# Kernel optimization log

Hardware: AMD Instinct MI355X
Metric: run time of the kernel (lower is better)

The kernel has to match this reference:

```python
"""One layer of a bidirectional hybrid encoder trunk with parallel head groups (Hymba-style).

Inputs:
  x : (BATCH, SEQ, D_MODEL) residual stream
  p : (DEPTH, BATCH, SEQ, PLE_DIM) per-layer input embeddings
  plus per-layer parameters stacked along a leading DEPTH axis.
Output: (BATCH, SEQ, D_MODEL).

Per layer:
  h = RMSNorm(x); one combined input projection h @ w_in whose columns are partitioned into
  [MLA q-latent | MLA kv-latent | MLA shared rope key | Hyena (x0, x1, v)];
  group A: multi-head latent attention (low-rank q and kv, decoupled rotary key, QK-norm), bidirectional;
  group B: order-2 Hyena, centred width-3 short conv, bidirectional implicit long filter via FFT;
  per-group output RMSNorm, concatenation over groups, one output projection, residual add;
  RMSNorm -> gated MLP with centred depthwise conv (width 3) -> residual add;
  per-layer embedding: RMSNorm(p[i] @ w_ple) * sigmoid(x @ w_ple_gate) added to the residual.
"""
import math
import jax, jax.numpy as jnp
from jax import lax

D_MODEL = 1024
BATCH = 8
SEQ = 2048
DEPTH = 1

PLE_DIM = 256
EPS = 1e-6
N_HEADS_MLA = 8
QK_NOPE_DIM = 64
QK_ROPE_DIM = 32
QK_HEAD_DIM = QK_NOPE_DIM + QK_ROPE_DIM
V_HEAD_DIM = 64
Q_LORA_RANK = 768
KV_LORA_RANK = 256
MLA_WIDTH = N_HEADS_MLA * V_HEAD_DIM
ROPE_BASE = 10000.0
Q_BLOCK = 128
HYENA_WIDTH = 512
FILTER_EMB_DIM = 33
FILTER_ORDER = 64
DECAY_TARGET = 1e-2
FAST_DECAY_PCT = 0.3
SLOW_DECAY_PCT = 1.5
MIX_WIDTH = MLA_WIDTH + HYENA_WIDTH
IN_PROJ_WIDTH = Q_LORA_RANK + KV_LORA_RANK + QK_ROPE_DIM + 3 * HYENA_WIDTH
D_FF = 2816


def _rmsnorm(x, g):
    xf = x.astype(jnp.float32)
    y = xf * lax.rsqrt(jnp.mean(xf * xf, axis=-1, keepdims=True) + EPS)
    return (y * g.astype(jnp.float32)).astype(x.dtype)


def _dwconv3(x, w, b):
    xp = jnp.pad(x, ((0, 0), (1, 1), (0, 0)))
    return xp[:, :-2] * w[0] + xp[:, 1:-1] * w[1] + xp[:, 2:] * w[2] + b


def _rope(x, cos, sin):
    x1, x2 = jnp.split(x.astype(jnp.float32), 2, axis=-1)
    return jnp.concatenate([x1 * cos - x2 * sin, x2 * cos + x1 * sin], axis=-1).astype(x.dtype)


def _block_attention(q, k, v):
    B, S, H, Dq = q.shape
    nb = S // Q_BLOCK
    qb = q.reshape(B, nb, Q_BLOCK, H, Dq).transpose(1, 0, 2, 3, 4)
    scale = Dq ** -0.5

    def one_block(qi):
        s = jnp.einsum('bqhd,bkhd->bhqk', qi, k, preferred_element_type=jnp.float32) * scale
        w = jax.nn.softmax(s, axis=-1).astype(v.dtype)
        return jnp.einsum('bhqk,bkhd->bqhd', w, v)

    o = lax.map(one_block, qb)
    return o.transpose(1, 0, 2, 3, 4).reshape(B, S, H, v.shape[-1])


def _hyena_filters(L, w1, b1, w2, b2, w3, b3, w_out, freq):
    f32 = jnp.float32
    t = jnp.linspace(0.0, 1.0, L, dtype=f32)[:, None]
    bands = (FILTER_EMB_DIM - 1) // 2
    fb = jnp.linspace(1e-4, bands - 1, bands, dtype=f32)
    w = 2.0 * math.pi * jnp.arange(L, dtype=f32) / L
    ang = w[:, None] * fb[None, :]
    z = jnp.concatenate([t, jnp.cos(ang), -jnp.sin(ang)], axis=-1)
    fr = freq.astype(f32)
    h = jnp.sin(fr * (z @ w1.astype(f32) + b1.astype(f32)))
    h = jnp.sin(fr * (h @ w2.astype(f32) + b2.astype(f32)))
    h = jnp.sin(fr * (h @ w3.astype(f32) + b3.astype(f32)))
    h = h @ w_out.astype(f32)
    min_decay = math.log(DECAY_TARGET) / FAST_DECAY_PCT
    max_decay = math.log(DECAY_TARGET) / SLOW_DECAY_PCT
    deltas = jnp.abs(jnp.linspace(min_decay, max_decay, HYENA_WIDTH, dtype=f32))
    decay = jnp.exp(-t * deltas[None, :])
    h = h.reshape(L, 2, HYENA_WIDTH) * decay[:, None, :]
    return h[:, 0], h[:, 1]


def _bidir_long_conv(u, h_fwd, h_bwd, bias):
    B, L, C = u.shape
    n = 2 * L
    kcirc = jnp.concatenate([h_fwd, jnp.zeros((1, C), jnp.float32), h_bwd[1:][::-1]], axis=0)
    uf32 = u.astype(jnp.float32)
    uf = jnp.fft.rfft(uf32, n=n, axis=1)
    kf = jnp.fft.rfft(kcirc, n=n, axis=0)
    y = jnp.fft.irfft(uf * kf[None], n=n, axis=1)[:, :L]
    return (y + uf32 * bias.astype(jnp.float32)).astype(u.dtype)


def setup_inputs(seed: int = 0) -> dict:
    key = jax.random.key(seed)
    ks = iter(jax.random.split(key, 40))

    def nrm(shape, scale):
        return jax.random.normal(next(ks), shape, jnp.float32) * scale

    def gain(n):
        return 1.0 + nrm((DEPTH, n), 0.01)

    return {
        "x": nrm((BATCH, SEQ, D_MODEL), 1.0),
        "p": nrm((DEPTH, BATCH, SEQ, PLE_DIM), 1.0),
        "norm_mix": gain(D_MODEL),
        "w_in": nrm((DEPTH, D_MODEL, IN_PROJ_WIDTH), D_MODEL ** -0.5),
        "short_conv_w": nrm((DEPTH, 3, 3 * HYENA_WIDTH), 3 ** -0.5),
        "short_conv_b": nrm((DEPTH, 3 * HYENA_WIDTH), 0.01),
        "q_norm": gain(Q_LORA_RANK),
        "w_uq": nrm((DEPTH, Q_LORA_RANK, N_HEADS_MLA * QK_HEAD_DIM), Q_LORA_RANK ** -0.5),
        "kv_norm": gain(KV_LORA_RANK),
        "w_ukv": nrm((DEPTH, KV_LORA_RANK, N_HEADS_MLA * (QK_NOPE_DIM + V_HEAD_DIM)), KV_LORA_RANK ** -0.5),
        "qk_norm_q": gain(QK_HEAD_DIM),
        "qk_norm_k": gain(QK_HEAD_DIM),
        "filt_w1": nrm((DEPTH, FILTER_EMB_DIM, FILTER_ORDER), FILTER_EMB_DIM ** -0.5),
        "filt_b1": nrm((DEPTH, FILTER_ORDER), 0.01),
        "filt_w2": nrm((DEPTH, FILTER_ORDER, FILTER_ORDER), FILTER_ORDER ** -0.5),
        "filt_b2": nrm((DEPTH, FILTER_ORDER), 0.01),
        "filt_w3": nrm((DEPTH, FILTER_ORDER, FILTER_ORDER), FILTER_ORDER ** -0.5),
        "filt_b3": nrm((DEPTH, FILTER_ORDER), 0.01),
        "filt_w_out": nrm((DEPTH, FILTER_ORDER, 2 * HYENA_WIDTH), FILTER_ORDER ** -0.5),
        "filt_freq": gain(FILTER_ORDER),
        "hyena_bias": nrm((DEPTH, HYENA_WIDTH), 1.0),
        "out_norm_attn": gain(MLA_WIDTH),
        "out_norm_hyena": gain(HYENA_WIDTH),
        "w_out": nrm((DEPTH, MIX_WIDTH, D_MODEL), MIX_WIDTH ** -0.5),
        "norm_ffn": gain(D_MODEL),
        "w_up": nrm((DEPTH, D_MODEL, 2 * D_FF), D_MODEL ** -0.5),
        "ffn_conv_w": nrm((DEPTH, 3, 2 * D_FF), 3 ** -0.5),
        "ffn_conv_b": nrm((DEPTH, 2 * D_FF), 0.01),
        "w_down": nrm((DEPTH, D_FF, D_MODEL), D_FF ** -0.5),
        "w_ple": nrm((DEPTH, PLE_DIM, D_MODEL), PLE_DIM ** -0.5),
        "w_ple_gate": nrm((DEPTH, D_MODEL, D_MODEL), D_MODEL ** -0.5),
        "ple_norm": gain(D_MODEL),
    }


def reference(x, p, norm_mix, w_in, short_conv_w, short_conv_b, q_norm, w_uq, kv_norm, w_ukv,
              qk_norm_q, qk_norm_k, filt_w1, filt_b1, filt_w2, filt_b2, filt_w3, filt_b3,
              filt_w_out, filt_freq, hyena_bias, out_norm_attn, out_norm_hyena, w_out,
              norm_ffn, w_up, ffn_conv_w, ffn_conv_b, w_down, w_ple, w_ple_gate, ple_norm):
    B, S, _ = x.shape
    H = N_HEADS_MLA
    pos = jnp.arange(S, dtype=jnp.float32)
    inv_freq = ROPE_BASE ** (-jnp.arange(0, QK_ROPE_DIM, 2, dtype=jnp.float32) / QK_ROPE_DIM)
    ang = pos[:, None] * inv_freq[None, :]
    cos = jnp.cos(ang)[:, None, :]
    sin = jnp.sin(ang)[:, None, :]
    c1 = Q_LORA_RANK
    c2 = c1 + KV_LORA_RANK
    c3 = c2 + QK_ROPE_DIM

    for i in range(DEPTH):
        h = _rmsnorm(x, norm_mix[i])
        proj = h @ w_in[i]
        c_q, c_kv, k_pe, u_h = proj[..., :c1], proj[..., c1:c2], proj[..., c2:c3], proj[..., c3:]

        q = (_rmsnorm(c_q, q_norm[i]) @ w_uq[i]).reshape(B, S, H, QK_HEAD_DIM)
        kv = (_rmsnorm(c_kv, kv_norm[i]) @ w_ukv[i]).reshape(B, S, H, QK_NOPE_DIM + V_HEAD_DIM)
        k_nope, v = kv[..., :QK_NOPE_DIM], kv[..., QK_NOPE_DIM:]
        k_pe_h = jnp.broadcast_to(k_pe[:, :, None, :], (B, S, H, QK_ROPE_DIM))
        k = jnp.concatenate([k_nope, k_pe_h], axis=-1)
        q = _rmsnorm(q, qk_norm_q[i])
        k = _rmsnorm(k, qk_norm_k[i])
        q = jnp.concatenate([q[..., :QK_NOPE_DIM], _rope(q[..., QK_NOPE_DIM:], cos, sin)], axis=-1)
        k = jnp.concatenate([k[..., :QK_NOPE_DIM], _rope(k[..., QK_NOPE_DIM:], cos, sin)], axis=-1)
        y_attn = _block_attention(q, k, v).reshape(B, S, MLA_WIDTH)

        u_h = _dwconv3(u_h, short_conv_w[i], short_conv_b[i])
        x0, x1, vh = jnp.split(u_h, 3, axis=-1)
        h_fwd, h_bwd = _hyena_filters(S, filt_w1[i], filt_b1[i], filt_w2[i], filt_b2[i],
                                      filt_w3[i], filt_b3[i], filt_w_out[i], filt_freq[i])
        y_hyena = x0 * _bidir_long_conv(x1 * vh, h_fwd, h_bwd, hyena_bias[i])

        y_mix = jnp.concatenate([_rmsnorm(y_attn, out_norm_attn[i]),
                                 _rmsnorm(y_hyena, out_norm_hyena[i])], axis=-1)
        x = x + y_mix @ w_out[i]

        h = _rmsnorm(x, norm_ffn[i])
        up = _dwconv3(h @ w_up[i], ffn_conv_w[i], ffn_conv_b[i])
        g, u = up[..., :D_FF], up[..., D_FF:]
        x = x + (jax.nn.silu(g) * u) @ w_down[i]

        e = _rmsnorm(p[i] @ w_ple[i], ple_norm[i])
        x = x + jax.nn.sigmoid(x @ w_ple_gate[i]) * e
    return x
```

## Files before the change

kernel.hip:

```cpp
#include <hip/hip_runtime.h>
#include <hip/hip_cooperative_groups.h>
#include <cstdio>
namespace cg = cooperative_groups;

#ifndef N_LAUNCH_MODE
#define N_LAUNCH_MODE 1
#endif
#ifndef PROBE_REP
#define PROBE_REP -1
#endif
#ifndef NAIVE_ATTN
#define NAIVE_ATTN 0
#endif
#ifndef NAIVE_HYENA
#define NAIVE_HYENA 0
#endif

typedef unsigned short bf16_t;
typedef short bf16x8 __attribute__((ext_vector_type(8)));
typedef float f32x4 __attribute__((ext_vector_type(4)));
typedef float f32x16 __attribute__((ext_vector_type(16)));
typedef unsigned u32x4 __attribute__((ext_vector_type(4)));
typedef unsigned u32x2 __attribute__((ext_vector_type(2)));
#define LAS __attribute__((address_space(3)))
#define DI __device__ __forceinline__

constexpr int MTOK = 16384, SEQ = 2048, NB = 8, DM = 1024, PLE = 256;
constexpr int NH = 8, QKD = 96, NOPE = 64, ROPE = 32, VD = 64, QL = 768, KVL = 256;
constexpr int HYW = 512, INW = 2592, INWP = 2816, MLAW = 1056, DFF = 2816;
constexpr float EPS = 1e-6f;
constexpr int NTHREADS = 512;
constexpr int LDS_BYTES = 160 * 1024 - 4096;

constexpr size_t MiB = 1024 * 1024;
constexpr size_t WS_WIN = 0;
constexpr size_t WS_WUQ = WS_WIN + (size_t)INWP * DM * 2;
constexpr size_t WS_WUKV = WS_WUQ + (size_t)QL * QL * 2;
constexpr size_t WS_WOUT = WS_WUKV + (size_t)1024 * KVL * 2;
constexpr size_t WS_WUP = WS_WOUT + (size_t)DM * DM * 2;
constexpr size_t WS_WDOWN = WS_WUP + (size_t)2 * DFF * DM * 2;
constexpr size_t WS_WPLE = WS_WDOWN + (size_t)DM * DFF * 2;
constexpr size_t WS_WGATE = WS_WPLE + (size_t)DM * PLE * 2;
constexpr size_t WS_WEND = WS_WGATE + (size_t)DM * DM * 2;
static_assert(WS_WEND <= 29 * MiB, "weights");
constexpr size_t WS_STATS = 29 * MiB;
constexpr size_t WS_BAR = 29 * MiB + 512 * 1024;
constexpr size_t WS_KFIL = 30 * MiB;
constexpr size_t WS_PB = 34 * MiB;
constexpr size_t WS_X = 42 * MiB;
constexpr size_t WS_Y = 75 * MiB;
constexpr size_t WS_Z = 109 * MiB;
constexpr size_t WS_Q = 157 * MiB;
constexpr size_t WS_K = 181 * MiB;
constexpr size_t WS_V = 205 * MiB;
constexpr size_t WS_YHT = 221 * MiB;
constexpr size_t WS_YATT = 237 * MiB;
constexpr size_t WS_ACT = 141 * MiB;
constexpr size_t WS_KRAW2 = WS_YATT;

struct P {
    const float *x, *p, *norm_mix, *w_in, *sc_w, *sc_b, *q_norm, *w_uq, *kv_norm, *w_ukv, *qk_nq, *qk_nk,
        *f_w1, *f_b1, *f_w2, *f_b2, *f_w3, *f_b3, *f_wout, *f_freq, *hy_bias, *on_attn, *on_hy, *w_out,
        *norm_ffn, *w_up, *fc_w, *fc_b, *w_down, *w_ple, *w_gate, *ple_norm;
    float* out; unsigned char* ws;
};

DI int o_tid() { int t = threadIdx.x; asm volatile("" : "+v"(t)); return t; }
DI int o_bid() { int t = blockIdx.x; asm volatile("" : "+s"(t)); return t; }
DI int o_nb() { int t = gridDim.x; asm volatile("" : "+s"(t)); return t; }
DI bf16_t f2bf(float f) { unsigned u = __float_as_uint(f); u += 0x7FFFu + ((u >> 16) & 1u); return (bf16_t)(u >> 16); }
DI float bf2f(bf16_t b) { return __uint_as_float(((unsigned)b) << 16); }
typedef __bf16 bf16x2_t __attribute__((ext_vector_type(2)));
typedef float f32x2_t __attribute__((ext_vector_type(2)));
DI unsigned pkbf(float a, float b) { f32x2_t f = {a, b}; bf16x2_t h = __builtin_convertvector(f, bf16x2_t); return __builtin_bit_cast(unsigned, h); }
DI unsigned pk2(float lo, float hi) { return (unsigned)f2bf(lo) | ((unsigned)f2bf(hi) << 16); }
DI float lo2f(unsigned w) { return __uint_as_float(w << 16); }
DI float hi2f(unsigned w) { return __uint_as_float(w & 0xffff0000u); }

namespace pg8 {
constexpr int BM = 256, BK = 64, HALF = 128, HTB = HALF * BK * 2, STAGE_BYTES = 8 * HTB, NXCD = 8, WGM = 8;
__host__ __device__ __forceinline__ int lds_byte(int r, int c) { const int st = (r >> 4) * 2 + (c >> 5), rr = r & 15, cc = c & 31, ob = rr * 64 + cc * 2; return st * 1024 + (ob ^ (((ob >> 9) & 1) << 5)); }
__host__ __device__ __forceinline__ void stage_rc(int b, int& R, int& C) { const int st = b / 1024, sb = b % 1024, swz = sb ^ (((sb >> 9) & 1) << 5); R = (st >> 1) * 16 + swz / 64; C = (st & 1) * 32 + (swz % 64) / 2; }
__host__ __device__ __forceinline__ int perm32(int rho) { const int n = rho >> 4, i = rho & 15; return 8 * (i >> 2) + 4 * n + (i & 3); }
struct Unit { int pm, pn; };
struct Gemm { const bf16_t* A; const bf16_t* Bt; int K, lda, nM, nN, TS, GS; int ldb = 0; int rperm = 0; int permB = 1; };
struct StaticOrder {
    int nM, nN, nwg, G, c;
    __host__ __device__ void init(int nM_, int nN_, int G_, int c_) { nM = nM_; nN = nN_; nwg = nM * nN; G = G_; c = c_; }
    __host__ __device__ bool next(int i, Unit& u) const {
        const long L = (long)i * G + c; if (L >= nwg) return false;
        int wgid = (int)L; { const int q = nwg / NXCD, r = nwg % NXCD, xcd = wgid % NXCD, off = wgid / NXCD; wgid = (xcd < r ? xcd * (q + 1) : r * (q + 1) + (xcd - r) * q) + off; }
        const int nig = WGM * nN, gid = wgid / nig, fm = gid * WGM, gsz = (nM - fm) < WGM ? (nM - fm) : WGM;
        u.pm = fm + ((wgid % nig) % gsz); u.pn = (wgid % nig) / gsz; return true;
    }
};
DI unsigned cvt_pk_bf16(float lo, float hi) { unsigned r; asm volatile("v_cvt_pk_bf16_f32 %0, %1, %2" : "=v"(r) : "v"(lo), "v"(hi)); return r; }

template <class Epi>
__device__ __forceinline__ void gemm_phase(LAS unsigned char* lds, const Gemm g, const StaticOrder& S, const Epi& E) {
    const int tid = o_tid(), wid = __builtin_amdgcn_readfirstlane(tid >> 6), lane = tid & 63, wr = wid >> 2, wc = wid & 3, fr = lane & 15, fq = lane >> 4;
    const int K = g.K, nt = K / BK, ldb = g.ldb ? g.ldb : K;
    unsigned voffA[2], voffB[2];
#pragma unroll
    for (int i = 0; i < 2; ++i) { int R, C; stage_rc(tid * 16 + i * 8192, R, C);
        const int rs = g.rperm ? (4 * (R & 15) + ((R >> 4) & 3)) : (R & 63);
        voffA[i] = (unsigned)(((R >> 6) * g.GS + rs) * g.lda + C) * 2u; const int Rb = g.permB ? ((R & ~31) + perm32(R & 31)) : R; voffB[i] = (unsigned)(Rb * ldb + C) * 2u; }
    const size_t kstep = (size_t)(BK * 2);
    const size_t hstepA = (size_t)(2 * g.GS) * g.lda * 2, tstepA = (size_t)g.TS * g.lda * 2;
    const size_t hstepB = (size_t)HALF * ldb * 2, tstepB = 2 * hstepB;
    const unsigned ldsw = (unsigned)wid * 1024u;
    const int aoff = lds_byte(wr * 64 + fr, fq * 8), boff = lds_byte(wc * 32 + fr, fq * 8);
#define PG8_SA(b, h) (((b) * 2 + (h)) * HTB)
#define PG8_SB(b, h) ((4 + (b) * 2 + (h)) * HTB)
#define PG8_STAGE(bufoff, gbase, voff) do { _Pragma("unroll") for (int _i = 0; _i < 2; ++_i) \
        __builtin_amdgcn_global_load_lds((const unsigned*)((const char*)(gbase) + (voff)[_i]), (LAS unsigned*)(lds + (bufoff) + ldsw + _i * 8192), 16, 0, 0); } while (0)
#define PG8_LDA(dst, b, h) do { _Pragma("unroll") for (int m = 0; m < 4; ++m) _Pragma("unroll") for (int k = 0; k < 2; ++k) dst[m][k] = *(const LAS bf16x8*)(lds + PG8_SA(b, h) + aoff + m * 2048 + k * 1024); } while (0)
#define PG8_LDB(dst, b, h) do { _Pragma("unroll") for (int n = 0; n < 2; ++n) _Pragma("unroll") for (int k = 0; k < 2; ++k) dst[n][k] = *(const LAS bf16x8*)(lds + PG8_SB(b, h) + boff + n * 2048 + k * 1024); } while (0)
#define PG8_MMA(ai, bj, At, Bt) do { __builtin_amdgcn_s_setprio(1); _Pragma("unroll") for (int m = 0; m < 4; ++m) _Pragma("unroll") for (int n = 0; n < 2; ++n) _Pragma("unroll") for (int k = 0; k < 2; ++k) \
        acc[ai][bj][m][n] = __builtin_amdgcn_mfma_f32_16x16x32_bf16(Bt[n][k], At[m][k], acc[ai][bj][m][n], 0, 0, 0); __builtin_amdgcn_s_setprio(0); } while (0)
#define PG8_WAIT_V(n) asm volatile("s_waitcnt vmcnt(" #n ")" ::: "memory")
#define PG8_WAIT_L(n) asm volatile("s_waitcnt lgkmcnt(" #n ")" ::: "memory")
#define PG8_BAR __builtin_amdgcn_s_barrier()
#define PG8_SCHED __builtin_amdgcn_sched_barrier(0)
    Unit cur, nxt; int ui = 0;
    if (!S.next(0, cur)) return;
    f32x4 acc[2][2][4][2];
    if constexpr (Epi::PREFETCH) E.prefetch(cur, wr, wc, lane);
    if constexpr (Epi::INIT) E.init(acc, cur, wr, wc, fr, fq);
    else {
#pragma unroll
    for (int a = 0; a < 2; ++a)
#pragma unroll
        for (int b = 0; b < 2; ++b)
#pragma unroll
            for (int m = 0; m < 4; ++m)
#pragma unroll
                for (int n = 0; n < 2; ++n) acc[a][b][m][n] = (f32x4){0.f, 0.f, 0.f, 0.f};
    }
    bf16x8 At[4][2], B0[2][2], B1[2][2];
    const char* cA = (const char*)g.A + (size_t)cur.pm * tstepA; const char* cB = (const char*)g.Bt + (size_t)cur.pn * tstepB;
    PG8_STAGE(PG8_SB(0, 0), cB, voffB); PG8_STAGE(PG8_SA(0, 0), cA, voffA); PG8_STAGE(PG8_SB(0, 1), cB + hstepB, voffB); PG8_STAGE(PG8_SA(0, 1), cA + hstepA, voffA);
    if (wr == 1) PG8_BAR;
    PG8_WAIT_V(4); PG8_BAR;
    PG8_STAGE(PG8_SB(1, 0), cB + kstep, voffB); PG8_STAGE(PG8_SA(1, 0), cA + kstep, voffA); PG8_STAGE(PG8_SB(1, 1), cB + hstepB + kstep, voffB);
    PG8_WAIT_V(6); PG8_BAR;
    for (;;) {
        const bool has_next = S.next(ui + 1, nxt);
        const char* nA = has_next ? (const char*)g.A + (size_t)nxt.pm * tstepA : cA; const char* nB = has_next ? (const char*)g.Bt + (size_t)nxt.pn * tstepB : cB;
        for (int t = 0; t < nt; t += 2) {
            const bool last = (t == nt - 2);
            const char* a1 = cA + (size_t)(t + 1) * kstep;
            const char* a2 = last ? nA : cA + (size_t)(t + 2) * kstep; const char* b2 = last ? nB : cB + (size_t)(t + 2) * kstep;
            const char* a3 = a2 + kstep; const char* b3 = b2 + kstep;
            PG8_LDB(B0, 0, 0); PG8_SCHED; PG8_LDA(At, 0, 0); PG8_STAGE(PG8_SA(1, 1), a1 + hstepA, voffA);
            PG8_WAIT_L(8); PG8_BAR; PG8_WAIT_L(0); PG8_MMA(0, 0, At, B0); PG8_BAR; PG8_SCHED;
            PG8_LDB(B1, 0, 1); PG8_STAGE(PG8_SB(0, 0), b2, voffB);
            PG8_BAR; PG8_WAIT_L(0); PG8_MMA(0, 1, At, B1); PG8_BAR;
            PG8_LDA(At, 0, 1); PG8_STAGE(PG8_SA(0, 0), a2, voffA);
            PG8_BAR; PG8_WAIT_L(0); PG8_MMA(1, 0, At, B0); PG8_BAR; PG8_SCHED;
            PG8_STAGE(PG8_SB(0, 1), b2 + hstepB, voffB);
            PG8_WAIT_V(6); PG8_BAR; PG8_MMA(1, 1, At, B1); PG8_BAR;
            PG8_LDB(B0, 1, 0); PG8_SCHED; PG8_LDA(At, 1, 0); PG8_STAGE(PG8_SA(0, 1), a2 + hstepA, voffA);
            PG8_WAIT_L(8); PG8_BAR; PG8_WAIT_L(0); PG8_MMA(0, 0, At, B0); PG8_BAR; PG8_SCHED;
            PG8_LDB(B1, 1, 1); PG8_STAGE(PG8_SB(1, 0), b3, voffB);
            PG8_BAR; PG8_WAIT_L(0); PG8_MMA(0, 1, At, B1); PG8_BAR;
            PG8_LDA(At, 1, 1); PG8_STAGE(PG8_SA(1, 0), a3, voffA);
            PG8_BAR; PG8_WAIT_L(0); PG8_MMA(1, 0, At, B0); PG8_BAR; PG8_SCHED;
            PG8_STAGE(PG8_SB(1, 1), b3 + hstepB, voffB);
            PG8_WAIT_V(6); PG8_BAR; PG8_MMA(1, 1, At, B1); PG8_BAR;
        }
        E(acc, cur, wr, wc, fr, fq);
        if (!has_next) break;
        if constexpr (Epi::PREFETCH) E.prefetch(nxt, wr, wc, lane);
        if constexpr (Epi::INIT) E.init(acc, nxt, wr, wc, fr, fq);
        else {
#pragma unroll
        for (int a = 0; a < 2; ++a)
#pragma unroll
            for (int b = 0; b < 2; ++b)
#pragma unroll
                for (int m = 0; m < 4; ++m)
#pragma unroll
                    for (int n = 0; n < 2; ++n) acc[a][b][m][n] = (f32x4){0.f, 0.f, 0.f, 0.f};
        }
        cur = nxt; cA = nA; cB = nB; ++ui;
    }
    PG8_WAIT_V(0);
    if (wr == 0) PG8_BAR;
    PG8_BAR;
#undef PG8_SA
#undef PG8_SB
#undef PG8_STAGE
#undef PG8_LDA
#undef PG8_LDB
#undef PG8_MMA
#undef PG8_WAIT_V
#undef PG8_WAIT_L
#undef PG8_BAR
#undef PG8_SCHED
}
}
typedef f32x4 Acc[2][2][4][2];

struct EpiProj {
    static constexpr bool PREFETCH = false;
    static constexpr bool INIT = false;
    bf16_t* projm; const float* rs1; float* ssq_q; float* ssq_kv; int dry;
    DI void operator()(const Acc& acc, const pg8::Unit& u, int wr, int wc, int fr, int fq) const {
        asm volatile("" : "+v"(fr), "+v"(fq));
        float rsv[2][4];
#pragma unroll
        for (int ai = 0; ai < 2; ++ai)
#pragma unroll
            for (int m = 0; m < 4; ++m) rsv[ai][m] = rs1[u.pm * 256 + ai * 128 + wr * 64 + m * 16 + fr];
#pragma unroll
        for (int ai = 0; ai < 2; ++ai)
#pragma unroll
            for (int m = 0; m < 4; ++m) {
                const int row = u.pm * 256 + ai * 128 + wr * 64 + m * 16 + fr; const float rs = rsv[ai][m]; float ss = 0.f;
#pragma unroll
                for (int bj = 0; bj < 2; ++bj)
                    { const int c0 = u.pn * 256 + bj * 128 + wc * 32 + 8 * fq; const f32x4 v0 = acc[ai][bj][m][0] * rs, v1 = acc[ai][bj][m][1] * rs;
                        if (c0 < MLAW) { u32x4 w; w.x = pkbf(v0[0], v0[1]); w.y = pkbf(v0[2], v0[3]); w.z = pkbf(v1[0], v1[1]); w.w = pkbf(v1[2], v1[3]); *(u32x4*)(projm + (size_t)row * MLAW + c0) = w;
                            ss += v0[0] * v0[0] + v0[1] * v0[1] + v0[2] * v0[2] + v0[3] * v0[3] + v1[0] * v1[0] + v1[1] * v1[1] + v1[2] * v1[2] + v1[3] * v1[3]; }
                    }
                if (u.pn <= 3 && !dry) { ss += __shfl_xor(ss, 16); ss += __shfl_xor(ss, 32); if (fq == 0) atomicAdd((u.pn < 3 ? ssq_q : ssq_kv) + row, ss); }
            }
    }
};
struct EpiHyT {
    static constexpr bool PREFETCH = false;
    static constexpr bool INIT = false;
    bf16_t* uhT; const float* rs1;
    DI void operator()(const Acc& acc, const pg8::Unit& u, int wr, int wc, int fr, int fq) const {
        asm volatile("" : "+v"(fr), "+v"(fq));
        f32x4 rsv[2][2];
#pragma unroll
        for (int bj = 0; bj < 2; ++bj)
#pragma unroll
            for (int n = 0; n < 2; ++n) rsv[bj][n] = *(const f32x4*)(rs1 + u.pn * 256 + bj * 128 + wc * 32 + 8 * fq + 4 * n);
#pragma unroll
        for (int ai = 0; ai < 2; ++ai)
#pragma unroll
            for (int m = 0; m < 4; ++m) {
                const int ch = u.pm * 256 + ai * 128 + wr * 64 + m * 16 + fr;
#pragma unroll
                for (int bj = 0; bj < 2; ++bj)
                    { const int c0 = u.pn * 256 + bj * 128 + wc * 32 + 8 * fq; const f32x4 v0 = acc[ai][bj][m][0] * rsv[bj][0], v1 = acc[ai][bj][m][1] * rsv[bj][1];
                        u32x4 w; w.x = pkbf(v0[0], v0[1]); w.y = pkbf(v0[2], v0[3]); w.z = pkbf(v1[0], v1[1]); w.w = pkbf(v1[2], v1[3]); *(u32x4*)(uhT + (size_t)ch * MTOK + c0) = w; }
            }
    }
};
struct EpiQ {
    static constexpr bool PREFETCH = false;
    static constexpr bool INIT = false;
    bf16_t* qraw; const float* ssq_q;
    DI void operator()(const Acc& acc, const pg8::Unit& u, int wr, int wc, int fr, int fq) const {
        asm volatile("" : "+v"(fr), "+v"(fq));
        float rsv[2][4];
#pragma unroll
        for (int ai = 0; ai < 2; ++ai)
#pragma unroll
            for (int m = 0; m < 4; ++m) rsv[ai][m] = ssq_q[u.pm * 256 + ai * 128 + wr * 64 + m * 16 + fr];
#pragma unroll
        for (int ai = 0; ai < 2; ++ai)
#pragma unroll
            for (int m = 0; m < 4; ++m) {
                const int row = u.pm * 256 + ai * 128 + wr * 64 + m * 16 + fr; const float rs = rsqrtf(rsv[ai][m] * (1.0f / QL) + EPS);
#pragma unroll
                for (int bj = 0; bj < 2; ++bj)
                    { const int c0 = u.pn * 256 + bj * 128 + wc * 32 + 8 * fq; const f32x4 v0 = acc[ai][bj][m][0] * rs, v1 = acc[ai][bj][m][1] * rs;
                        u32x4 w; w.x = pkbf(v0[0], v0[1]); w.y = pkbf(v0[2], v0[3]); w.z = pkbf(v1[0], v1[1]); w.w = pkbf(v1[2], v1[3]); *(u32x4*)(qraw + (size_t)row * QL + c0) = w; }
                asm volatile("" ::: "memory");
            }
    }
};
struct EpiK {
    static constexpr bool PREFETCH = false;
    static constexpr bool INIT = false;
    bf16_t* kraw; const float* ssq_kv;
    DI void operator()(const Acc& acc, const pg8::Unit& u, int wr, int wc, int fr, int fq) const {
        asm volatile("" : "+v"(fr), "+v"(fq));
        float rsv[2][4];
#pragma unroll
        for (int ai = 0; ai < 2; ++ai)
#pragma unroll
            for (int m = 0; m < 4; ++m) rsv[ai][m] = ssq_kv[u.pm * 256 + ai * 128 + wr * 64 + m * 16 + fr];
#pragma unroll
        for (int ai = 0; ai < 2; ++ai)
#pragma unroll
            for (int m = 0; m < 4; ++m) {
                const int row = u.pm * 256 + ai * 128 + wr * 64 + m * 16 + fr; const float rs = rsqrtf(rsv[ai][m] * (1.0f / KVL) + EPS);
#pragma unroll
                for (int bj = 0; bj < 2; ++bj)
                    { const int c0 = u.pn * 256 + bj * 128 + wc * 32 + 8 * fq; const f32x4 v0 = acc[ai][bj][m][0] * rs, v1 = acc[ai][bj][m][1] * rs;
                        u32x4 w; w.x = pkbf(v0[0], v0[1]); w.y = pkbf(v0[2], v0[3]); w.z = pkbf(v1[0], v1[1]); w.w = pkbf(v1[2], v1[3]); *(u32x4*)(kraw + (size_t)row * 512 + c0) = w; }
            }
    }
};
struct EpiVT {
    static constexpr bool PREFETCH = false;
    static constexpr bool INIT = false;
    bf16_t* vt; const float* ssq_kv;
    DI void operator()(const Acc& acc, const pg8::Unit& u, int wr, int wc, int fr, int fq) const {
        asm volatile("" : "+v"(fr), "+v"(fq));
        f32x4 rsv[2][2];
#pragma unroll
        for (int bj = 0; bj < 2; ++bj)
#pragma unroll
            for (int n = 0; n < 2; ++n) { const f32x4 q = *(const f32x4*)(ssq_kv + u.pn * 256 + bj * 128 + wc * 32 + 8 * fq + 4 * n);
#pragma unroll
                for (int j = 0; j < 4; ++j) rsv[bj][n][j] = rsqrtf(q[j] * (1.0f / KVL) + EPS); }
#pragma unroll
        for (int ai = 0; ai < 2; ++ai)
#pragma unroll
            for (int m = 0; m < 4; ++m) {
                const int ch = u.pm * 256 + ai * 128 + wr * 64 + m * 16 + fr;
#pragma unroll
                for (int bj = 0; bj < 2; ++bj)
                    { const int c0 = u.pn * 256 + bj * 128 + wc * 32 + 8 * fq, b = c0 >> 11, s0 = c0 & 2047; const f32x4 v0 = acc[ai][bj][m][0] * rsv[bj][0], v1 = acc[ai][bj][m][1] * rsv[bj][1];
                        u32x4 w; w.x = pkbf(v0[0], v0[1]); w.y = pkbf(v0[2], v0[3]); w.z = pkbf(v1[0], v1[1]); w.w = pkbf(v1[2], v1[3]); *(u32x4*)(vt + ((size_t)b * 512 + ch) * SEQ + s0) = w; }
            }
    }
};
struct EpiOut {
    static constexpr bool PREFETCH = false;
    static constexpr bool INIT = true;
    const bf16_t* xb; bf16_t* x1b; float* ssq2; int dry;
    DI void init(Acc& acc, const pg8::Unit& u, int wr, int wc, int fr, int fq) const {
        asm volatile("" : "+v"(fr), "+v"(fq));
#pragma unroll
        for (int ai = 0; ai < 2; ++ai)
#pragma unroll
            for (int m = 0; m < 4; ++m) { const int row = u.pm * 256 + ai * 128 + wr * 64 + m * 16 + fr;
#pragma unroll
                for (int bj = 0; bj < 2; ++bj)
                    { const u32x4 w = *(const u32x4*)(xb + (size_t)row * DM + u.pn * 256 + bj * 128 + wc * 32 + 8 * fq);
                        acc[ai][bj][m][0] = (f32x4){lo2f(w.x), hi2f(w.x), lo2f(w.y), hi2f(w.y)}; acc[ai][bj][m][1] = (f32x4){lo2f(w.z), hi2f(w.z), lo2f(w.w), hi2f(w.w)}; } }
    }
    DI void operator()(const Acc& acc, const pg8::Unit& u, int wr, int wc, int fr, int fq) const {
        asm volatile("" : "+v"(fr), "+v"(fq));
#pragma unroll
        for (int ai = 0; ai < 2; ++ai)
#pragma unroll
            for (int m = 0; m < 4; ++m) {
                const int row = u.pm * 256 + ai * 128 + wr * 64 + m * 16 + fr; float ss = 0.f;
#pragma unroll
                for (int bj = 0; bj < 2; ++bj)
                    { const int c0 = u.pn * 256 + bj * 128 + wc * 32 + 8 * fq; const size_t o = (size_t)row * DM + c0;
                        const f32x4 v0 = acc[ai][bj][m][0], v1 = acc[ai][bj][m][1];
                        u32x4 w; w.x = pkbf(v0[0], v0[1]); w.y = pkbf(v0[2], v0[3]); w.z = pkbf(v1[0], v1[1]); w.w = pkbf(v1[2], v1[3]); *(u32x4*)(x1b + o) = w;
                        ss += v0[0] * v0[0] + v0[1] * v0[1] + v0[2] * v0[2] + v0[3] * v0[3] + v1[0] * v1[0] + v1[1] * v1[1] + v1[2] * v1[2] + v1[3] * v1[3]; }
                ss += __shfl_xor(ss, 16); ss += __shfl_xor(ss, 32); if (fq == 0 && !dry) atomicAdd(ssq2 + row, ss);
            }
    }
};
struct EpiPle {
    static constexpr bool PREFETCH = false;
    static constexpr bool INIT = false;
    bf16_t* eraw; float* ssq_e; int dry;
    DI void operator()(const Acc& acc, const pg8::Unit& u, int wr, int wc, int fr, int fq) const {
        asm volatile("" : "+v"(fr), "+v"(fq));
#pragma unroll
        for (int ai = 0; ai < 2; ++ai)
#pragma unroll
            for (int m = 0; m < 4; ++m) {
                const int row = u.pm * 256 + ai * 128 + wr * 64 + m * 16 + fr; float ss = 0.f;
#pragma unroll
                for (int bj = 0; bj < 2; ++bj)
                    { const int c0 = u.pn * 256 + bj * 128 + wc * 32 + 8 * fq; const f32x4 v0 = acc[ai][bj][m][0], v1 = acc[ai][bj][m][1];
                        u32x4 w; w.x = pkbf(v0[0], v0[1]); w.y = pkbf(v0[2], v0[3]); w.z = pkbf(v1[0], v1[1]); w.w = pkbf(v1[2], v1[3]); *(u32x4*)(eraw + (size_t)row * DM + c0) = w;
                        ss += v0[0] * v0[0] + v0[1] * v0[1] + v0[2] * v0[2] + v0[3] * v0[3] + v1[0] * v1[0] + v1[1] * v1[1] + v1[2] * v1[2] + v1[3] * v1[3]; }
                ss += __shfl_xor(ss, 16); ss += __shfl_xor(ss, 32); if (fq == 0 && !dry) atomicAdd(ssq_e + row, ss);                asm volatile("" ::: "memory");
            }
    }
};
DI float dpp_prev16(float v) { return __builtin_bit_cast(float, __builtin_amdgcn_update_dpp(0, __builtin_bit_cast(int, v), 0x121, 0xf, 0xf, false)); }
DI float dpp_next16(float v) { return __builtin_bit_cast(float, __builtin_amdgcn_update_dpp(0, __builtin_bit_cast(int, v), 0x12f, 0xf, 0xf, false)); }
struct EpiFfn {
    static constexpr bool PREFETCH = true;
    static constexpr bool INIT = false;
    bf16_t* act; const float* ssq2; const float* cw; const float* cb; LAS float* slots;
    DI void prefetch(const pg8::Unit& u, int wr, int wc, int lane) const {
        asm volatile("" : "+v"(lane) :: "memory");
        LAS float* sl = slots + (wr * 4 + wc) * 384;
        const int pi = lane >> 3, fg = lane & 7, fb = u.pn * 128 + wc * 32 + 4 * fg;
        const float* src = ((pi & 3) == 3) ? (cb + (pi >> 2) * DFF + fb) : (cw + (pi & 3) * (2 * DFF) + (pi >> 2) * DFF + fb);
        __builtin_amdgcn_global_load_lds((const unsigned*)src, (LAS unsigned*)sl, 16, 0, 0);
#pragma unroll
        for (int ai = 0; ai < 2; ++ai) { const int tk = u.pm * 248 - 1 + (2 * ai + wr) * 62 + lane; const int tc = tk < 0 ? 0 : (tk >= MTOK ? MTOK - 1 : tk);
            __builtin_amdgcn_global_load_lds((const unsigned*)(ssq2 + tc), (LAS unsigned*)(sl + 256 + ai * 64), 4, 0, 0); }
    }
    DI void operator()(const Acc& acc, const pg8::Unit& u, int wr, int wc, int fr, int fq) const {
        asm volatile("" : "+v"(fr), "+v"(fq));
        LAS float* sl = slots + (wr * 4 + wc) * 384;
        f32x4 rsa[2];
#pragma unroll
        for (int ai = 0; ai < 2; ++ai) rsa[ai] = *(const LAS f32x4*)(sl + 256 + ai * 64 + 4 * fr);
#pragma unroll
        for (int ai = 0; ai < 2; ++ai) {
            const int tok0 = u.pm * 248 - 1 + (2 * ai + wr) * 62 + 4 * fr;
            float rsv[4], sP[4], sN[4];
#pragma unroll
            for (int m = 0; m < 4; ++m) { rsv[m] = rsqrtf(rsa[ai][m] * (1.0f / DM) + EPS); const int t = (tok0 + m) & 2047; sP[m] = (t == 2047) ? 0.f : rsv[m]; sN[m] = (t == 0) ? 0.f : rsv[m]; }
#pragma unroll
            for (int n = 0; n < 2; ++n) {
                const int f0 = u.pn * 128 + wc * 32 + 8 * fq + 4 * n;
                unsigned pk[2][4];
#pragma unroll
                for (int jp = 0; jp < 2; ++jp) {
                    float r[2][4];
#pragma unroll
                    for (int jj = 0; jj < 2; ++jj) {
                        const int j = 2 * jp + jj;
                        float gc[4];
#pragma unroll
                        for (int half = 0; half < 2; ++half) {
                            const LAS float* pp = sl + (4 * half) * 32 + 8 * fq + 4 * n + j; const float w0 = pp[0], w1 = pp[32], w2 = pp[64], bb = pp[96];
                            float x[4], xp[4], xn[4];
#pragma unroll
                            for (int m = 0; m < 4; ++m) { const float a = acc[ai][half][m][n][j]; x[m] = a * rsv[m]; xp[m] = a * sP[m]; xn[m] = a * sN[m]; }
                            const float pe = __builtin_bit_cast(float, __builtin_amdgcn_update_dpp(0, __builtin_bit_cast(int, xp[3]), 0x111, 0xf, 0xf, true));
                            const float ne = __builtin_bit_cast(float, __builtin_amdgcn_update_dpp(0, __builtin_bit_cast(int, xn[0]), 0x101, 0xf, 0xf, true));
#pragma unroll
                            for (int m = 0; m < 4; ++m) {
                                const float pv = (m == 0) ? pe : xp[m > 0 ? m - 1 : 0], nv = (m == 3) ? ne : xn[m < 3 ? m + 1 : 3];
                                const float cv = w0 * pv + w1 * x[m] + w2 * nv + bb;
                                if (half == 0) gc[m] = cv; else r[jj][m] = gc[m] * __builtin_amdgcn_rcpf(1.0f + __builtin_amdgcn_exp2f(-1.4426950408889634f * gc[m])) * cv; }
                        }
                    }
#pragma unroll
                    for (int m = 0; m < 4; ++m) pk[jp][m] = pkbf(r[0][m], r[1][m]);
                    __builtin_amdgcn_sched_barrier(0);
                }
#pragma unroll
                for (int m = 0; m < 4; ++m) {
                    const int L = 4 * fr + m, tk = tok0 + m;
                    if (L >= 1 && L <= 62 && tk >= 0 && tk < MTOK) { u32x2 w; w.x = pk[0][m]; w.y = pk[1][m]; *(u32x2*)(act + (size_t)tk * DFF + f0) = w; }
                }
            }
        }
    }
};
struct EpiDown {
    static constexpr bool PREFETCH = false;
    static constexpr bool INIT = true;
    const bf16_t* x1b; bf16_t* x2b; int dry;
    DI void init(Acc& acc, const pg8::Unit& u, int wr, int wc, int fr, int fq) const {
        asm volatile("" : "+v"(fr), "+v"(fq));
#pragma unroll
        for (int ai = 0; ai < 2; ++ai)
#pragma unroll
            for (int m = 0; m < 4; ++m) { const int row = u.pm * 256 + ai * 128 + wr * 64 + m * 16 + fr;
#pragma unroll
                for (int bj = 0; bj < 2; ++bj)
                    { const u32x4 w = *(const u32x4*)(x1b + (size_t)row * DM + u.pn * 256 + bj * 128 + wc * 32 + 8 * fq);
                        acc[ai][bj][m][0] = (f32x4){lo2f(w.x), hi2f(w.x), lo2f(w.y), hi2f(w.y)}; acc[ai][bj][m][1] = (f32x4){lo2f(w.z), hi2f(w.z), lo2f(w.w), hi2f(w.w)}; } }
    }
    DI void operator()(const Acc& acc, const pg8::Unit& u, int wr, int wc, int fr, int fq) const {
        asm volatile("" : "+v"(fr), "+v"(fq));
        if (dry) return;
#pragma unroll
        for (int ai = 0; ai < 2; ++ai)
#pragma unroll
            for (int m = 0; m < 4; ++m) {
                const int row = u.pm * 256 + ai * 128 + wr * 64 + m * 16 + fr;
#pragma unroll
                for (int bj = 0; bj < 2; ++bj)
                    { const int c0 = u.pn * 256 + bj * 128 + wc * 32 + 8 * fq; const size_t o = (size_t)row * DM + c0;
                        const f32x4 v0 = acc[ai][bj][m][0], v1 = acc[ai][bj][m][1];
                        u32x4 w; w.x = pkbf(v0[0], v0[1]); w.y = pkbf(v0[2], v0[3]); w.z = pkbf(v1[0], v1[1]); w.w = pkbf(v1[2], v1[3]); *(u32x4*)(x2b + o) = w; }
            }
    }
};
struct EpiGate {
    static constexpr bool PREFETCH = false;
    static constexpr bool INIT = false;
    float* out; const bf16_t* x2b; const bf16_t* eraw; const float* ssq_e; const float* gn; int dry;
    DI void operator()(const Acc& acc, const pg8::Unit& u, int wr, int wc, int fr, int fq) const {
        asm volatile("" : "+v"(fr), "+v"(fq));
        float rsv[2][4];
#pragma unroll
        for (int ai = 0; ai < 2; ++ai)
#pragma unroll
            for (int m = 0; m < 4; ++m) rsv[ai][m] = ssq_e[u.pm * 256 + ai * 128 + wr * 64 + m * 16 + fr];
#pragma unroll
        for (int ai = 0; ai < 2; ++ai)
#pragma unroll
            for (int m = 0; m < 4; ++m) {
                const int row = u.pm * 256 + ai * 128 + wr * 64 + m * 16 + fr; const float rs = rsqrtf(rsv[ai][m] * (1.0f / DM) + EPS);
#pragma unroll
                for (int bj = 0; bj < 2; ++bj)
#pragma unroll
                    for (int n = 0; n < 2; ++n) {
                        const int c0 = u.pn * 256 + bj * 128 + wc * 32 + 8 * fq + 4 * n; const size_t o = (size_t)row * DM + c0;
                        const u32x2 ew = *(const u32x2*)(eraw + o); const f32x4 g4 = *(const f32x4*)(gn + c0); const f32x4 a = acc[ai][bj][m][n];
                        f32x4 e; e[0] = lo2f(ew.x); e[1] = hi2f(ew.x); e[2] = lo2f(ew.y); e[3] = hi2f(ew.y);
                        const u32x2 xw = *(const u32x2*)(x2b + o); f32x4 v = (f32x4){lo2f(xw.x), hi2f(xw.x), lo2f(xw.y), hi2f(xw.y)};
#pragma unroll
                        for (int j = 0; j < 4; ++j) v[j] += __builtin_amdgcn_rcpf(1.0f + __builtin_amdgcn_exp2f(-1.4426950408889634f * a[j])) * e[j] * rs * g4[j];
                        if (!dry) *(f32x4*)(out + o) = v; }
                if (m & 1) asm volatile("" ::: "memory");
            }
    }
};

DI float wt_gain(const P& p, int mode, int k) {
    switch (mode) { case 1: return p.norm_mix[k]; case 2: return p.q_norm[k]; case 3: return p.kv_norm[k]; case 4: return k < 512 ? p.on_attn[k] : p.on_hy[k - 512]; case 5: return p.norm_ffn[k]; default: return 1.0f; }
}
DI void wt_tile_wave(const P& p, const float* __restrict__ src, bf16_t* __restrict__ dst, int K, int N, int tk, int tn, int mode, LAS float* lw, int lane) {
    const int k0 = tk * 64, n0 = tn * 64;
#pragma unroll
    for (int i = 0; i < 16; ++i) { const int idx = lane + 64 * i, kk = idx >> 4, c4 = idx & 15, n = n0 + 4 * c4;
        f32x4 v = (f32x4){0.f, 0.f, 0.f, 0.f}; if (n < N) v = *(const f32x4*)(src + (size_t)(k0 + kk) * N + n);
        lw[kk * 65 + 4 * c4] = v[0]; lw[kk * 65 + 4 * c4 + 1] = v[1]; lw[kk * 65 + 4 * c4 + 2] = v[2]; lw[kk * 65 + 4 * c4 + 3] = v[3]; }
#pragma unroll
    for (int i = 0; i < 8; ++i) { const int idx = lane + 64 * i, nn = idx >> 3, k8 = idx & 7, n = n0 + nn, k = k0 + 8 * k8;
        float v[8];
#pragma unroll
        for (int j = 0; j < 8; ++j) v[j] = lw[(8 * k8 + j) * 65 + nn] * wt_gain(p, mode, k + j);
        if (n < N) { int dr = n; if (mode == 5) { dr = (n < DFF) ? ((n >> 7) * 256 + (n & 127)) : (((n - DFF) >> 7) * 256 + 128 + ((n - DFF) & 127)); }
            if (mode == 3) { dr = ((n & 127) < 64) ? ((n >> 7) * 64 + (n & 63)) : (512 + (n >> 7) * 64 + (n & 63)); }
            u32x4 w; w.x = pkbf(v[0], v[1]); w.y = pkbf(v[2], v[3]); w.z = pkbf(v[4], v[5]); w.w = pkbf(v[6], v[7]);
            *(u32x4*)(dst + (size_t)dr * K + k) = w; } }
}
DI void phase_prep(const P& p, LAS unsigned char* lds) {
    const int bid = o_bid(), nb = o_nb(), tid = o_tid(), lane = tid & 63, wid = tid >> 6;
    unsigned char* ws = p.ws;
    { LAS float* lw = (LAS float*)(lds + wid * (64 * 65 * 4));
      const int gw = bid * 8 + wid, nw = nb * 8;
      int base = 0;
#define WT_JOB(SRC, DST, KK, NN, MODE) do { const int tK = (KK) / 64, tN = ((NN) + 63) / 64, nt = tK * tN; \
          for (int t = ((gw - base) % nw + nw) % nw; t < nt; t += nw) wt_tile_wave(p, (SRC), (bf16_t*)(ws + (DST)), (KK), (NN), t % tK, t / tK, (MODE), lw, lane); \
          base += nt; } while (0)
      WT_JOB(p.w_up, WS_WUP, DM, 2 * DFF, 5);
      WT_JOB(p.w_down, WS_WDOWN, DFF, DM, 0);
      WT_JOB(p.w_in, WS_WIN, DM, INW, 1);
      WT_JOB(p.w_out, WS_WOUT, DM, DM, 4);
      WT_JOB(p.w_gate, WS_WGATE, DM, DM, 0);
      WT_JOB(p.w_uq, WS_WUQ, QL, QL, 2);
      WT_JOB(p.w_ukv, WS_WUKV, KVL, 1024, 3);
      WT_JOB(p.w_ple, WS_WPLE, PLE, DM, 0);
#undef WT_JOB
    }
    { u32x4* z = (u32x4*)(ws + WS_WIN + (size_t)INW * DM * 2); const int n16 = (INWP - INW) * DM * 2 / 16;
      for (int i = bid * NTHREADS + tid; i < n16; i += nb * NTHREADS) z[i] = (u32x4){0u, 0u, 0u, 0u}; }
    { float* st = (float*)(ws + WS_STATS) + MTOK; for (int i = bid * NTHREADS + tid; i < 4 * MTOK; i += nb * NTHREADS) st[i] = 0.f; }
    { bf16_t* xb = (bf16_t*)(ws + WS_X); float* rs1 = (float*)(ws + WS_STATS);
      for (int row0 = (bid * 8 + wid) * 4; row0 < MTOK; row0 += nb * 32) {
          f32x4 v[4][4];
#pragma unroll
          for (int r = 0; r < 4; ++r)
#pragma unroll
              for (int i = 0; i < 4; ++i) v[r][i] = ((const f32x4*)(p.x + (size_t)(row0 + r) * DM))[lane + 64 * i];
#pragma unroll
          for (int r = 0; r < 4; ++r) { float ss = 0.f;
#pragma unroll
              for (int i = 0; i < 4; ++i) { const f32x4 t = v[r][i]; ss += t[0] * t[0] + t[1] * t[1] + t[2] * t[2] + t[3] * t[3];
                  u32x2 w; w.x = pkbf(t[0], t[1]); w.y = pkbf(t[2], t[3]); ((u32x2*)(xb + (size_t)(row0 + r) * DM))[lane + 64 * i] = w; }
#pragma unroll
              for (int o = 32; o >= 1; o >>= 1) ss += __shfl_xor(ss, o);
              if (lane == 0) rs1[row0 + r] = rsqrtf(ss * (1.0f / DM) + EPS); }
      } }
    { const f32x4* ps = (const f32x4*)p.p; u32x2* pd = (u32x2*)(ws + WS_PB);
      for (int i0 = bid * NTHREADS + tid; i0 < MTOK * PLE / 4; i0 += 8 * nb * NTHREADS) {
          f32x4 v[8];
#pragma unroll
          for (int k = 0; k < 8; ++k) { const int i = i0 + k * nb * NTHREADS; v[k] = (i < MTOK * PLE / 4) ? ps[i] : (f32x4){0.f, 0.f, 0.f, 0.f}; }
#pragma unroll
          for (int k = 0; k < 8; ++k) { const int i = i0 + k * nb * NTHREADS; if (i < MTOK * PLE / 4) { u32x2 w; w.x = pkbf(v[k][0], v[k][1]); w.y = pkbf(v[k][2], v[k][3]); pd[i] = w; } } } }
    { bf16_t* kfil = (bf16_t*)(ws + WS_KFIL);
      LAS float* h3s = (LAS float*)(lds + 8 * 64 * 65 * 4);
      for (int lg = bid; lg < SEQ / 8; lg += nb) {
          const int l = lg * 8 + wid;
          const float t = (float)l / (float)(SEQ - 1);
          const float w = 6.283185307179586f * (float)l / (float)SEQ;
          float z = 0.f;
          if (lane == 0) z = t;
          else if (lane <= 16) { const float fb = 1e-4f + (float)(lane - 1) * ((15.0f - 1e-4f) / 15.0f); z = cosf(w * fb); }
          else if (lane <= 32) { const float fb = 1e-4f + (float)(lane - 17) * ((15.0f - 1e-4f) / 15.0f); z = -sinf(w * fb); }
          const float fr = p.f_freq[lane];
          float a = p.f_b1[lane];
          for (int i = 0; i < 33; ++i) a += __shfl(z, i) * p.f_w1[i * 64 + lane];
          float h = sinf(fr * a);
          a = p.f_b2[lane];
          for (int i = 0; i < 64; ++i) a += __shfl(h, i) * p.f_w2[i * 64 + lane];
          h = sinf(fr * a);
          a = p.f_b3[lane];
          for (int i = 0; i < 64; ++i) a += __shfl(h, i) * p.f_w3[i * 64 + lane];
          h = sinf(fr * a);
          __syncthreads();
          h3s[wid * 64 + lane] = h;
          __syncthreads();
          float o[8][2];
#pragma unroll
          for (int q = 0; q < 8; ++q) { o[q][0] = 0.f; o[q][1] = 0.f; }
#pragma unroll 1
          for (int jb = 0; jb < 64; jb += 16) {
              float w0[16], w1[16];
              const float* wp = p.f_wout + (size_t)jb * 1024 + tid;
#pragma unroll
              for (int j = 0; j < 16; ++j) { w0[j] = wp[j * 1024]; w1[j] = wp[j * 1024 + 512]; }
#pragma unroll
              for (int j4 = 0; j4 < 4; ++j4) {
#pragma unroll
                  for (int q = 0; q < 8; ++q) { const f32x4 hv = *(const LAS f32x4*)(h3s + q * 64 + jb + 4 * j4);
#pragma unroll
                      for (int k = 0; k < 4; ++k) { o[q][0] += hv[k] * w0[4 * j4 + k]; o[q][1] += hv[k] * w1[4 * j4 + k]; } }
                  __builtin_amdgcn_sched_barrier(0); } }
          const float mind = logf(1e-2f) / 0.3f, maxd = logf(1e-2f) / 1.5f;
          const int c = tid; const float delta = fabsf(mind + (float)c * ((maxd - mind) / 511.0f));
          float ff[8], fb[8];
#pragma unroll
          for (int q = 0; q < 8; ++q) { const int lq = lg * 8 + q; const float tq = (float)lq / (float)(SEQ - 1); const float dec = expf(-tq * delta); ff[q] = o[q][0] * dec; fb[q] = o[q][1] * dec; }
          { bf16_t* row = kfil + (size_t)c * 4096;
            u32x4 w; w.x = pkbf(lg == 0 ? ff[0] : fb[0], fb[1]); w.y = pkbf(fb[2], fb[3]); w.z = pkbf(fb[4], fb[5]); w.w = pkbf(fb[6], fb[7]);
            *(u32x4*)(row + 2048 + 8 * lg) = w;
            bf16_t* f0 = row + 2041 - 8 * lg;
            f0[0] = f2bf(ff[7]); *(unsigned*)(f0 + 1) = pkbf(ff[6], ff[5]); *(unsigned*)(f0 + 3) = pkbf(ff[4], ff[3]); *(unsigned*)(f0 + 5) = pkbf(ff[2], ff[1]);
            if (lg != 0) f0[7] = f2bf(ff[0]); }
          if (lg == 0) kfil[(size_t)c * 4096] = 0;
      } }
}

DI void phase_qkprep(const P& p) {
    const int bid = o_bid(), nb = o_nb(), lane = o_tid() & 63, wid = o_tid() >> 6;
    unsigned char* ws = p.ws;
    const bf16_t* qraw = (const bf16_t*)p.out; const bf16_t* kraw = (const bf16_t*)(ws + WS_KRAW2); const bf16_t* projm = (const bf16_t*)(ws + WS_Y);
    bf16_t* Qh = (bf16_t*)(ws + WS_Q); bf16_t* Kh = (bf16_t*)(ws + WS_K);
    const int h = lane >> 3, sub = lane & 7;
    const float qscale = 0.10206207261596575f * 1.4426950408889634f;
    float gq[12], gk[12];
#pragma unroll
    for (int i = 0; i < 8; ++i) { gq[i] = p.qk_nq[8 * sub + i]; gk[i] = p.qk_nk[8 * sub + i]; }
#pragma unroll
    for (int e = 0; e < 2; ++e) { gq[8 + e] = p.qk_nq[64 + 2 * sub + e]; gq[10 + e] = p.qk_nq[80 + 2 * sub + e]; gk[8 + e] = p.qk_nk[64 + 2 * sub + e]; gk[10 + e] = p.qk_nk[80 + 2 * sub + e]; }
    float invf[2];
#pragma unroll
    for (int e = 0; e < 2; ++e) invf[e] = powf(10000.0f, -(float)(2 * sub + e) / 16.0f);
    for (int row0 = (bid * 8 + wid) * 2; row0 < MTOK; row0 += nb * 16) {
        u32x4 la[2][2]; unsigned l1[2][2], l2[2][2];
#pragma unroll
        for (int tt = 0; tt < 2; ++tt) {
            const int row = row0 + tt;
            const bf16_t* q = qraw + (size_t)row * QL + h * QKD; const bf16_t* k = kraw + (size_t)row * 512 + h * 64; const bf16_t* pe = projm + (size_t)row * MLAW + 1024;
            la[tt][0] = *(const u32x4*)(q + 8 * sub); l1[tt][0] = *(const unsigned*)(q + 64 + 2 * sub); l2[tt][0] = *(const unsigned*)(q + 80 + 2 * sub);
            la[tt][1] = *(const u32x4*)(k + 8 * sub); l1[tt][1] = *(const unsigned*)(pe + 2 * sub); l2[tt][1] = *(const unsigned*)(pe + 16 + 2 * sub);
        }
#pragma unroll
        for (int tt = 0; tt < 2; ++tt) {
        const int row = row0 + tt;
        const int b = row >> 11, s = row & 2047;
        float cs[2], sn[2];
#pragma unroll
        for (int e = 0; e < 2; ++e) { const float ang = (float)s * invf[e]; sn[e] = sinf(ang); cs[e] = cosf(ang); }
#pragma unroll
        for (int which = 0; which < 2; ++which) {
            float v[12];
            { const u32x4 a = la[tt][which]; const unsigned r1 = l1[tt][which], r2 = l2[tt][which];
              v[0] = lo2f(a.x); v[1] = hi2f(a.x); v[2] = lo2f(a.y); v[3] = hi2f(a.y); v[4] = lo2f(a.z); v[5] = hi2f(a.z); v[6] = lo2f(a.w); v[7] = hi2f(a.w);
              v[8] = lo2f(r1); v[9] = hi2f(r1); v[10] = lo2f(r2); v[11] = hi2f(r2); }
            float ss = 0.f;
#pragma unroll
            for (int i = 0; i < 12; ++i) ss += v[i] * v[i];
            ss += __shfl_xor(ss, 1); ss += __shfl_xor(ss, 2); ss += __shfl_xor(ss, 4);
            const float rs = rsqrtf(ss * (1.0f / QKD) + EPS) * (which == 0 ? qscale : 1.0f);
#pragma unroll
            for (int i = 0; i < 12; ++i) v[i] *= rs * (which == 0 ? gq[i] : gk[i]);
            float r[4];
#pragma unroll
            for (int e = 0; e < 2; ++e) { r[e] = v[8 + e] * cs[e] - v[10 + e] * sn[e]; r[2 + e] = v[10 + e] * cs[e] + v[8 + e] * sn[e]; }
            bf16_t* dst = (which == 0 ? Qh : Kh) + ((size_t)(b * NH + h) * SEQ + s) * QKD;
            u32x4 w; w.x = pkbf(v[0], v[1]); w.y = pkbf(v[2], v[3]); w.z = pkbf(v[4], v[5]); w.w = pkbf(v[6], v[7]);
            *(u32x4*)(dst + 8 * sub) = w; *(unsigned*)(dst + 64 + 2 * sub) = pkbf(r[0], r[1]); *(unsigned*)(dst + 80 + 2 * sub) = pkbf(r[2], r[3]);
        }
        }
    }
}

DI void phase_mixprep(const P& p, unsigned char* shm) {
    const int bid = o_bid(), nb = o_nb(), tid = o_tid(), lane = tid & 63, wid = tid >> 6;
    unsigned char* ws = p.ws;
    const bf16_t* yatt = (const bf16_t*)(ws + WS_YATT); const bf16_t* yhT = (const bf16_t*)(ws + WS_YHT); bf16_t* ymix = (bf16_t*)p.out;
    bf16_t* tile = (bf16_t*)shm;
    float* part = (float*)(shm + 512 * 66 * 2);
    for (int t0 = bid; t0 < MTOK / 64; t0 += nb) {
        const int m0 = t0 * 64;
        u32x4 ar[8], hr[8];
#pragma unroll
        for (int i = 0; i < 8; ++i) ar[i] = *(const u32x4*)(yatt + (size_t)(m0 + wid + 8 * i) * 512 + lane * 8);
#pragma unroll
        for (int i = 0; i < 8; ++i) { const int idx = tid + NTHREADS * i, c = idx >> 3, q = idx & 7; hr[i] = *(const u32x4*)(yhT + (size_t)c * MTOK + m0 + q * 8); }
#pragma unroll
        for (int i = 0; i < 8; ++i) {
            const size_t row = m0 + wid + 8 * i; const u32x4 a = ar[i];
            float v[8] = {lo2f(a.x), hi2f(a.x), lo2f(a.y), hi2f(a.y), lo2f(a.z), hi2f(a.z), lo2f(a.w), hi2f(a.w)}; float ss = 0.f;
#pragma unroll
            for (int k = 0; k < 8; ++k) ss += v[k] * v[k];
#pragma unroll
            for (int o = 32; o >= 1; o >>= 1) ss += __shfl_xor(ss, o);
            const float rs = rsqrtf(ss * (1.0f / 512) + EPS);
            u32x4 w; w.x = pkbf(v[0] * rs, v[1] * rs); w.y = pkbf(v[2] * rs, v[3] * rs); w.z = pkbf(v[4] * rs, v[5] * rs); w.w = pkbf(v[6] * rs, v[7] * rs);
            *(u32x4*)(ymix + row * DM + lane * 8) = w;
        }
#pragma unroll
        for (int i = 0; i < 8; ++i) { const int idx = tid + NTHREADS * i, c = idx >> 3, q = idx & 7; const u32x4 a = hr[i];
            unsigned* d = (unsigned*)(tile + c * 66 + q * 8); d[0] = a.x; d[1] = a.y; d[2] = a.z; d[3] = a.w; }
        __syncthreads();
        { const int tok = lane, part_i = wid; float ss = 0.f;
          for (int c = part_i * 64; c < part_i * 64 + 64; ++c) { const float v = bf2f(tile[c * 66 + tok]); ss += v * v; }
          part[part_i * 64 + tok] = ss; }
        __syncthreads();
        { const int tok = lane, part_i = wid; float ss = 0.f;
#pragma unroll
          for (int i = 0; i < 8; ++i) ss += part[i * 64 + tok];
          const float rs = rsqrtf(ss * (1.0f / 512) + EPS);
          bf16_t* dst = ymix + (size_t)(m0 + tok) * DM + 512 + part_i * 64;
#pragma unroll
          for (int g = 0; g < 8; ++g) { float v[8];
#pragma unroll
              for (int i = 0; i < 8; ++i) v[i] = bf2f(tile[(part_i * 64 + g * 8 + i) * 66 + tok]) * rs;
              u32x4 w; w.x = pkbf(v[0], v[1]); w.y = pkbf(v[2], v[3]); w.z = pkbf(v[4], v[5]); w.w = pkbf(v[6], v[7]); *(u32x4*)(dst + g * 8) = w; } }
        __syncthreads();
    }
}

DI void phase_g1(const P& p, LAS unsigned char* shm, int dry) {
    unsigned char* ws = p.ws; float* st = (float*)(ws + WS_STATS);
    { pg8::Gemm g{(const bf16_t*)(ws + WS_X), (const bf16_t*)(ws + WS_WIN), DM, DM, 64, 5, 256, 64};
      pg8::StaticOrder S; S.init(g.nM, g.nN, o_nb(), o_bid());
      EpiProj E{(bf16_t*)(ws + WS_Y), st, st + MTOK, st + 2 * MTOK, dry};
      pg8::gemm_phase(shm, g, S, E); }
    { pg8::Gemm g{(const bf16_t*)(ws + WS_WIN) + (size_t)MLAW * DM, (const bf16_t*)(ws + WS_X), DM, DM, 6, 64, 256, 64};
      pg8::StaticOrder S; S.init(g.nM, g.nN, o_nb(), (o_bid() + 192) % o_nb());
      EpiHyT E{(bf16_t*)(ws + WS_Z), st};
      pg8::gemm_phase(shm, g, S, E); }
}
DI void phase_g23(const P& p, LAS unsigned char* shm) {
    unsigned char* ws = p.ws; float* st = (float*)(ws + WS_STATS);
    { pg8::Gemm g{(const bf16_t*)(ws + WS_Y), (const bf16_t*)(ws + WS_WUQ), QL, MLAW, 64, 3, 256, 64};
      pg8::StaticOrder S; S.init(g.nM, g.nN, o_nb(), o_bid());
      EpiQ E{(bf16_t*)p.out, st + MTOK};
      pg8::gemm_phase(shm, g, S, E); }
    { pg8::Gemm g{(const bf16_t*)(ws + WS_Y) + QL, (const bf16_t*)(ws + WS_WUKV), KVL, MLAW, 64, 2, 256, 64};
      pg8::StaticOrder S; S.init(g.nM, g.nN, o_nb(), (o_bid() + 64) % o_nb());
      EpiK E{(bf16_t*)(ws + WS_KRAW2), st + 2 * MTOK};
      pg8::gemm_phase(shm, g, S, E); }
    { pg8::Gemm g{(const bf16_t*)(ws + WS_WUKV) + (size_t)512 * KVL, (const bf16_t*)(ws + WS_Y) + QL, KVL, KVL, 2, 64, 256, 64, MLAW};
      pg8::StaticOrder S; S.init(g.nM, g.nN, o_nb(), (o_bid() + 192) % o_nb());
      EpiVT E{(bf16_t*)(ws + WS_V), st + 2 * MTOK};
      pg8::gemm_phase(shm, g, S, E); }
}
DI void phase_g4(const P& p, LAS unsigned char* shm, int dry) {
    unsigned char* ws = p.ws; float* st = (float*)(ws + WS_STATS);
    { pg8::Gemm g{(const bf16_t*)p.out, (const bf16_t*)(ws + WS_WOUT), DM, DM, 64, 4, 256, 64};
      pg8::StaticOrder S; S.init(g.nM, g.nN, o_nb(), o_bid());
      EpiOut E{(const bf16_t*)(ws + WS_X), (bf16_t*)(ws + WS_Y + 4096), st + 3 * MTOK, dry};
      pg8::gemm_phase(shm, g, S, E); }
    { pg8::Gemm g{(const bf16_t*)(ws + WS_PB), (const bf16_t*)(ws + WS_WPLE), PLE, PLE, 64, 4, 256, 64};
      pg8::StaticOrder S; S.init(g.nM, g.nN, o_nb(), o_bid());
      EpiPle E{(bf16_t*)(ws + WS_Z), st + 4 * MTOK, dry};
      pg8::gemm_phase(shm, g, S, E); }
}
DI void phase_g5(const P& p, LAS unsigned char* shm) {
    unsigned char* ws = p.ws; float* st = (float*)(ws + WS_STATS);
    pg8::Gemm g{(const bf16_t*)(ws + WS_Y + 4096) - DM, (const bf16_t*)(ws + WS_WUP), DM, DM, 67, 22, 248, 62, 0, 1};
    pg8::StaticOrder S; S.init(g.nM, g.nN, o_nb(), o_bid());
    EpiFfn E{(bf16_t*)(ws + WS_ACT), st + 3 * MTOK, p.fc_w, p.fc_b, (LAS float*)(shm + pg8::STAGE_BYTES)};
    pg8::gemm_phase(shm, g, S, E);
}
DI void phase_g6(const P& p, LAS unsigned char* shm, int dry) {
    unsigned char* ws = p.ws;
    pg8::Gemm g{(const bf16_t*)(ws + WS_ACT), (const bf16_t*)(ws + WS_WDOWN), DFF, DFF, 64, 4, 256, 64};
    pg8::StaticOrder S; S.init(g.nM, g.nN, o_nb(), o_bid());
    EpiDown E{(const bf16_t*)(ws + WS_Y + 4096), (bf16_t*)(ws + WS_X), dry};
    pg8::gemm_phase(shm, g, S, E);
}
DI void phase_g7(const P& p, LAS unsigned char* shm, int dry) {
    unsigned char* ws = p.ws; float* st = (float*)(ws + WS_STATS);
    pg8::Gemm g{(const bf16_t*)(ws + WS_X), (const bf16_t*)(ws + WS_WGATE), DM, DM, 64, 4, 256, 64};
    pg8::StaticOrder S; S.init(g.nM, g.nN, o_nb(), o_bid());
    EpiGate E{p.out, (const bf16_t*)(ws + WS_X), (const bf16_t*)(ws + WS_Z), st + 4 * MTOK, p.ple_norm, dry};
    pg8::gemm_phase(shm, g, S, E);
}

#define MFMA32(a, b, c) __builtin_amdgcn_mfma_f32_32x32x16_bf16((a), (b), (c), 0, 0, 0)
constexpr int AT_KRS = 208, AT_VRS = 136, AT_KBYTES = 64 * AT_KRS, AT_VBYTES = 64 * AT_VRS, AT_BUF = AT_KBYTES + AT_VBYTES;
DI void phase_attn(const P& p, LAS unsigned char* lds) {
    const int tid = o_tid(), lane = tid & 63, wid = tid >> 6, l31 = lane & 31, hl = lane >> 5;
    const int bid = o_bid(), nb = o_nb();
    const bf16_t* Qg = (const bf16_t*)(p.ws + WS_Q); const bf16_t* Kg = (const bf16_t*)(p.ws + WS_K); const bf16_t* Vg = (const bf16_t*)(p.ws + WS_V);
    bf16_t* Y = (bf16_t*)(p.ws + WS_YATT);
    const int kl0 = (tid / 12) * AT_KRS + (tid % 12) * 16, kl1 = ((512 + tid) / 12) * AT_KRS + ((512 + tid) % 12) * 16;
    const int vdv = tid >> 3, vpart = tid & 7, vl = vdv * AT_VRS + vpart * 16;
    for (int item = bid; item < 256; item += nb) {
        const int bh = item >> 2, q0 = (item & 3) * 512;
        bf16x8 Qf[2][6];
#pragma unroll
        for (int qb = 0; qb < 2; ++qb)
#pragma unroll
            for (int kk = 0; kk < 6; ++kk) Qf[qb][kk] = *(const bf16x8*)(Qg + ((size_t)bh * SEQ + q0 + 64 * wid + 32 * qb + l31) * QKD + 16 * kk + 8 * hl);
        f32x16 O[2][2];
#pragma unroll
        for (int a = 0; a < 2; ++a)
#pragma unroll
            for (int b = 0; b < 2; ++b)
#pragma unroll
                for (int i = 0; i < 16; ++i) O[a][b][i] = 0.f;
        float mrow[2] = {0.f, 0.f}, lsum[2] = {0.f, 0.f}; bool refs = false;
        const unsigned char* Kt = (const unsigned char*)(Kg + (size_t)bh * SEQ * QKD);
        const unsigned char* Vt = (const unsigned char*)(Vg + (size_t)bh * VD * SEQ) + (size_t)vdv * SEQ * 2 + vpart * 16;
        u32x4 kr0 = *(const u32x4*)(Kt + tid * 16), kr1 = (u32x4){0u, 0u, 0u, 0u}, vr = *(const u32x4*)(Vt);
        if (tid < 256) kr1 = *(const u32x4*)(Kt + (512 + tid) * 16);
        __syncthreads();
        *(LAS u32x4*)(lds + kl0) = kr0; if (tid < 256) *(LAS u32x4*)(lds + kl1) = kr1;
        *(LAS u32x2*)(lds + AT_KBYTES + vl) = (u32x2){vr.x, vr.y}; *(LAS u32x2*)(lds + AT_KBYTES + vl + 8) = (u32x2){vr.z, vr.w};
        __syncthreads();
#pragma unroll 1
        for (int it = 0; it < 32; ++it) {
            LAS unsigned char* kb_ = lds + (it & 1) * AT_BUF; LAS unsigned char* vb_ = kb_ + AT_KBYTES;
            if (it + 1 < 32) {
                kr0 = *(const u32x4*)(Kt + (size_t)(it + 1) * 12288 + tid * 16); if (tid < 256) kr1 = *(const u32x4*)(Kt + (size_t)(it + 1) * 12288 + (512 + tid) * 16);
                vr = *(const u32x4*)(Vt + (size_t)(it + 1) * 128); }
            f32x16 S[2][2];
#pragma unroll
            for (int a = 0; a < 2; ++a)
#pragma unroll
                for (int b = 0; b < 2; ++b)
#pragma unroll
                    for (int i = 0; i < 16; ++i) S[a][b][i] = 0.f;
#pragma unroll
            for (int kb = 0; kb < 2; ++kb)
#pragma unroll
                for (int kk = 0; kk < 6; ++kk) {
                    const bf16x8 a = *(const LAS bf16x8*)(kb_ + (32 * kb + l31) * AT_KRS + 32 * kk + 16 * hl);
                    S[kb][0] = MFMA32(a, Qf[0][kk], S[kb][0]); S[kb][1] = MFMA32(a, Qf[1][kk], S[kb][1]); }
#pragma unroll
            for (int qb = 0; qb < 2; ++qb) {
                float mx = S[0][qb][0];
#pragma unroll
                for (int i = 1; i < 16; ++i) mx = fmaxf(mx, S[0][qb][i]);
#pragma unroll
                for (int i = 0; i < 16; ++i) mx = fmaxf(mx, S[1][qb][i]);
                { const auto r = __builtin_amdgcn_permlane32_swap(__builtin_bit_cast(unsigned, mx), __builtin_bit_cast(unsigned, mx), false, false);
                  mx = fmaxf(__builtin_bit_cast(float, r[0]), __builtin_bit_cast(float, r[1])); }
                { const float rel = mx - mrow[qb]; const bool need = (it == 0) ? (fabsf(rel) > 8.0f) : (rel > 8.0f);
                  if (__builtin_amdgcn_ballot_w64(need) != 0ull) {
                      const float d = need ? rel : 0.f, alpha = (it == 0) ? 1.0f : __builtin_amdgcn_exp2f(-d);
                      mrow[qb] += d; lsum[qb] *= alpha; refs = true;
#pragma unroll
                      for (int dvb = 0; dvb < 2; ++dvb)
#pragma unroll
                          for (int i = 0; i < 16; ++i) O[dvb][qb][i] *= alpha;
                  } }
                if (refs) {
                    const float mm = mrow[qb];
#pragma unroll
                    for (int kb = 0; kb < 2; ++kb)
#pragma unroll
                        for (int i = 0; i < 16; ++i) S[kb][qb][i] -= mm;
                }
                float ps = 0.f;
#pragma unroll
                for (int kb = 0; kb < 2; ++kb)
#pragma unroll
                    for (int i = 0; i < 16; ++i) { const float e = __builtin_amdgcn_exp2f(S[kb][qb][i]); S[kb][qb][i] = e; ps += e; }
                lsum[qb] += ps;
            }
#pragma unroll
            for (int c = 0; c < 4; ++c) {
                const int kb = c >> 1, s8 = (c & 1) * 8;
                bf16x8 pf[2];
#pragma unroll
                for (int qb = 0; qb < 2; ++qb) { u32x4 w; w.x = pkbf(S[kb][qb][s8 + 0], S[kb][qb][s8 + 1]); w.y = pkbf(S[kb][qb][s8 + 2], S[kb][qb][s8 + 3]);
                    w.z = pkbf(S[kb][qb][s8 + 4], S[kb][qb][s8 + 5]); w.w = pkbf(S[kb][qb][s8 + 6], S[kb][qb][s8 + 7]); pf[qb] = __builtin_bit_cast(bf16x8, w); }
#pragma unroll
                for (int dvb = 0; dvb < 2; ++dvb) {
                    const LAS unsigned char* va = vb_ + (32 * dvb + l31) * AT_VRS + (16 * c + 4 * hl) * 2;
                    const u32x2 lo = *(const LAS u32x2*)va, hi = *(const LAS u32x2*)(va + 16);
                    const bf16x8 a = __builtin_bit_cast(bf16x8, (u32x4){lo.x, lo.y, hi.x, hi.y});
                    O[dvb][0] = MFMA32(a, pf[0], O[dvb][0]); O[dvb][1] = MFMA32(a, pf[1], O[dvb][1]); }
            }
            if (it + 1 < 32) {
                LAS unsigned char* kn = lds + ((it + 1) & 1) * AT_BUF;
                *(LAS u32x4*)(kn + kl0) = kr0; if (tid < 256) *(LAS u32x4*)(kn + kl1) = kr1;
                *(LAS u32x2*)(kn + AT_KBYTES + vl) = (u32x2){vr.x, vr.y}; *(LAS u32x2*)(kn + AT_KBYTES + vl + 8) = (u32x2){vr.z, vr.w}; }
            __syncthreads();
        }
        const int b = bh >> 3, h = bh & 7;
#pragma unroll
        for (int qb = 0; qb < 2; ++qb) {
            const float lt = lsum[qb] + __shfl_xor(lsum[qb], 32), inv = 1.0f / lt;
            bf16_t* dst = Y + ((size_t)b * SEQ + q0 + 64 * wid + 32 * qb + l31) * 512 + h * VD;
#pragma unroll
            for (int dvb = 0; dvb < 2; ++dvb)
#pragma unroll
                for (int g = 0; g < 4; g += 2) {
                    const unsigned a0 = pkbf(O[dvb][qb][4 * g] * inv, O[dvb][qb][4 * g + 1] * inv), a1 = pkbf(O[dvb][qb][4 * g + 2] * inv, O[dvb][qb][4 * g + 3] * inv);
                    const unsigned b0 = pkbf(O[dvb][qb][4 * g + 4] * inv, O[dvb][qb][4 * g + 5] * inv), b1 = pkbf(O[dvb][qb][4 * g + 6] * inv, O[dvb][qb][4 * g + 7] * inv);
                    const auto s0 = __builtin_amdgcn_permlane32_swap(a0, b0, false, false), s1 = __builtin_amdgcn_permlane32_swap(a1, b1, false, false);
                    u32x4 w; w.x = s0[0]; w.y = s1[0]; w.z = s0[1]; w.w = s1[1];
                    *(u32x4*)(dst + 32 * dvb + 8 * (g + hl)) = w; }
        }
    }
}

constexpr int HY_CS = 8224, HY_URS = 4880, HY_UP = 8 * HY_CS, HY_X0 = HY_UP + 8 * HY_URS, HY_END = HY_X0 + 8 * 2048 * 2;
static_assert(HY_END <= LDS_BYTES, "hyena LDS");
DI void phase_hyena(const P& p, LAS unsigned char* lds) {
    const int tid = o_tid(), lane = tid & 63, wid = tid >> 6, l31 = lane & 31, hl = lane >> 5;
    const int bid = o_bid(), nb = o_nb();
    const bf16_t* uhT = (const bf16_t*)(p.ws + WS_Z); const bf16_t* kfil = (const bf16_t*)(p.ws + WS_KFIL); bf16_t* yhT = (bf16_t*)(p.ws + WS_YHT);
    for (int c = bid; c < HYW; c += nb) {
        __syncthreads();
        { const bf16_t* kr = kfil + (size_t)c * 4096; const int q = tid;
          const u32x4 A = *(const u32x4*)(kr + 8 * q); const u32x4 B = (q < 511) ? *(const u32x4*)(kr + 8 * q + 8) : (u32x4){0u, 0u, 0u, 0u};
          const unsigned d[8] = {A.x, A.y, A.z, A.w, B.x, B.y, B.z, B.w};
#pragma unroll
          for (int r = 0; r < 8; ++r) { const int e = r >> 1; u32x4 o;
              if ((r & 1) == 0) { o.x = d[e]; o.y = d[e + 1]; o.z = d[e + 2]; o.w = d[e + 3]; }
              else { o.x = __builtin_amdgcn_alignbit(d[e + 1], d[e], 16); o.y = __builtin_amdgcn_alignbit(d[e + 2], d[e + 1], 16); o.z = __builtin_amdgcn_alignbit(d[e + 3], d[e + 2], 16); o.w = __builtin_amdgcn_alignbit(d[e + 4], d[e + 3], 16); }
              *(LAS u32x4*)(lds + r * HY_CS + 16 * q) = o; } }
        if (tid < 384) { const int b = tid / 48, k = tid % 48; LAS unsigned char* row = lds + HY_UP + b * HY_URS; const int off = (k < 24) ? k * 16 : (2240 * 2 + (k - 24) * 16); *(LAS u32x4*)(row + off) = (u32x4){0u, 0u, 0u, 0u}; }
        { float w0[3], w1[3], w2[3], bb[3];
#pragma unroll
          for (int a = 0; a < 3; ++a) { const int ch = a * HYW + c; w0[a] = p.sc_w[ch]; w1[a] = p.sc_w[1536 + ch]; w2[a] = p.sc_w[3072 + ch]; bb[a] = p.sc_b[ch]; }
#pragma unroll 2
          for (int i = 0; i < 4; ++i) {
              const int ch = tid + 512 * i, b = ch >> 8, t0 = (ch & 255) * 8, m0 = b * SEQ + t0;
              float r[3][8];
#pragma unroll
              for (int a = 0; a < 3; ++a) {
                  const bf16_t* row = uhT + (size_t)(a * HYW + c) * MTOK + m0;
                  const u32x4 v = *(const u32x4*)row; const float pv = t0 > 0 ? bf2f(row[-1]) : 0.f, nv = t0 < SEQ - 8 ? bf2f(row[8]) : 0.f;
                  const float x[10] = {pv, lo2f(v.x), hi2f(v.x), lo2f(v.y), hi2f(v.y), lo2f(v.z), hi2f(v.z), lo2f(v.w), hi2f(v.w), nv};
#pragma unroll
                  for (int k = 0; k < 8; ++k) r[a][k] = w0[a] * x[k] + w1[a] * x[k + 1] + w2[a] * x[k + 2] + bb[a];
              }
              u32x4 uo, xo;
              uo.x = pkbf(r[1][0] * r[2][0], r[1][1] * r[2][1]); uo.y = pkbf(r[1][2] * r[2][2], r[1][3] * r[2][3]); uo.z = pkbf(r[1][4] * r[2][4], r[1][5] * r[2][5]); uo.w = pkbf(r[1][6] * r[2][6], r[1][7] * r[2][7]);
              xo.x = pkbf(r[0][0], r[0][1]); xo.y = pkbf(r[0][2], r[0][3]); xo.z = pkbf(r[0][4], r[0][5]); xo.w = pkbf(r[0][6], r[0][7]);
              *(LAS u32x4*)(lds + HY_UP + b * HY_URS + (192 + t0) * 2) = uo; *(LAS u32x4*)(lds + HY_X0 + (b * SEQ + t0) * 2) = xo;
          } }
        __syncthreads();
        const int T0 = 256 * wid, rho = (-l31) & 7, bcol = l31 & 7, mcol = l31 >> 3;
        const LAS unsigned char* ap = lds + rho * HY_CS + 2 * (1856 - T0 + 8 * hl - l31 - rho);
        const LAS unsigned char* bp = lds + HY_UP + bcol * HY_URS + (64 * mcol + 8 * hl) * 2;
        f32x16 C0, C1;
#pragma unroll
        for (int i = 0; i < 16; ++i) { C0[i] = 0.f; C1[i] = 0.f; }
        bf16x8 am2 = *(const LAS bf16x8*)(ap - 64), am1 = *(const LAS bf16x8*)(ap - 32);
#pragma unroll 4
        for (int e = 0; e < 140; ++e) {
            const bf16x8 ac = *(const LAS bf16x8*)(ap + 32 * e); const bf16x8 bf = *(const LAS bf16x8*)(bp + 32 * e);
            C0 = MFMA32(ac, bf, C0); C1 = MFMA32(am2, bf, C1);
            am2 = am1; am1 = ac;
        }
        { const float bias = p.hy_bias[c];
#pragma unroll
          for (int rb = 0; rb < 2; ++rb)
#pragma unroll
              for (int g = 0; g < 4; g += 2) {
                  unsigned pw[2][2];
#pragma unroll
                  for (int gg = 0; gg < 2; ++gg) {
                      const int t0 = T0 + 64 * mcol + 32 * rb + 8 * (g + gg) + 4 * hl;
                      const u32x2 uw = *(const LAS u32x2*)(lds + HY_UP + bcol * HY_URS + (192 + t0) * 2), xw = *(const LAS u32x2*)(lds + HY_X0 + (bcol * SEQ + t0) * 2);
                      const float uu[4] = {lo2f(uw.x), hi2f(uw.x), lo2f(uw.y), hi2f(uw.y)}, xx[4] = {lo2f(xw.x), hi2f(xw.x), lo2f(xw.y), hi2f(xw.y)};
                      float y[4];
#pragma unroll
                      for (int j = 0; j < 4; ++j) { const float cv = rb == 0 ? C0[4 * (g + gg) + j] : C1[4 * (g + gg) + j]; y[j] = xx[j] * (cv + bias * uu[j]); }
                      pw[gg][0] = pkbf(y[0], y[1]); pw[gg][1] = pkbf(y[2], y[3]); }
                  const auto s0 = __builtin_amdgcn_permlane32_swap(pw[0][0], pw[1][0], false, false), s1 = __builtin_amdgcn_permlane32_swap(pw[0][1], pw[1][1], false, false);
                  u32x4 w; w.x = s0[0]; w.y = s1[0]; w.z = s0[1]; w.w = s1[1];
                  *(u32x4*)(yhT + (size_t)c * MTOK + bcol * SEQ + T0 + 64 * mcol + 32 * rb + 8 * (g + hl)) = w; } }
    }
}

DI void phase_attn_naive(const P& p) {
    const int lane = o_tid() & 63, wid = o_tid() >> 6;
    for (int vb = o_bid() * 8 + wid; vb < 64 * 32; vb += o_nb() * 8) {
    const int bh = vb >> 5, q = (vb & 31) * 64 + lane;
    const bf16_t* Q = (const bf16_t*)(p.ws + WS_Q) + ((size_t)bh * SEQ + q) * QKD;
    const bf16_t* K = (const bf16_t*)(p.ws + WS_K) + (size_t)bh * SEQ * QKD;
    const bf16_t* V = (const bf16_t*)(p.ws + WS_V) + (size_t)bh * VD * SEQ;
    float qv[QKD];
#pragma unroll
    for (int i = 0; i < QKD; ++i) qv[i] = bf2f(Q[i]);
    float o[VD];
#pragma unroll
    for (int i = 0; i < VD; ++i) o[i] = 0.f;
    float mx = -1e30f, l = 0.f;
    for (int k = 0; k < SEQ; ++k) {
        float s = 0.f;
#pragma unroll
        for (int i = 0; i < QKD; ++i) s += qv[i] * bf2f(K[(size_t)k * QKD + i]);
        const float mn = fmaxf(mx, s), al = exp2f(mx - mn), pr = exp2f(s - mn); mx = mn; l = l * al + pr;
#pragma unroll
        for (int i = 0; i < VD; ++i) o[i] = o[i] * al + pr * bf2f(V[(size_t)i * SEQ + k]);
    }
    const int b = bh >> 3, h = bh & 7; bf16_t* dst = (bf16_t*)(p.ws + WS_YATT) + ((size_t)(b * SEQ + q)) * 512 + h * VD;
#pragma unroll
    for (int i = 0; i < VD; ++i) dst[i] = f2bf(o[i] / l);
    }
}
DI void phase_hy_prep_naive(const P& p) {
    for (size_t idx = (size_t)o_bid() * NTHREADS + o_tid(); idx < (size_t)512 * MTOK; idx += (size_t)o_nb() * NTHREADS) {
    const int c = idx / MTOK, m = idx % MTOK, t = m & 2047;
    const bf16_t* uhT = (const bf16_t*)(p.ws + WS_Z);
    float r[3];
#pragma unroll
    for (int part = 0; part < 3; ++part) { const int ch = part * 512 + c; const bf16_t* row = uhT + (size_t)ch * MTOK + m;
        const float a = t > 0 ? bf2f(row[-1]) : 0.f, b = bf2f(row[0]), d = t < 2047 ? bf2f(row[1]) : 0.f;
        r[part] = a * p.sc_w[ch] + b * p.sc_w[1536 + ch] + d * p.sc_w[2 * 1536 + ch] + p.sc_b[ch]; }
    bf16_t* U = (bf16_t*)p.out; bf16_t* X0 = U + (size_t)512 * MTOK;
    U[idx] = f2bf(r[1] * r[2]); X0[idx] = f2bf(r[0]);
    }
}
DI void phase_hy_conv_naive(const P& p) {
    for (size_t idx = (size_t)o_bid() * NTHREADS + o_tid(); idx < (size_t)512 * MTOK; idx += (size_t)o_nb() * NTHREADS) {
    const int c = idx / MTOK, m = idx % MTOK, t = m & 2047, b = m >> 11;
    const bf16_t* U = (const bf16_t*)p.out + (size_t)c * MTOK + (size_t)b * SEQ; const bf16_t* X0 = (const bf16_t*)p.out + (size_t)512 * MTOK;
    const bf16_t* kr = (const bf16_t*)(p.ws + WS_KFIL) + (size_t)c * 4096;
    float acc = 0.f;
    for (int s = 0; s < SEQ; ++s) acc += bf2f(kr[2048 - t + s]) * bf2f(U[s]);
    const float y = bf2f(X0[idx]) * (acc + p.hy_bias[c] * bf2f(U[t]));
    ((bf16_t*)(p.ws + WS_YHT))[idx] = f2bf(y);
    }
}

#define XB_TMO      128
#define XB_XCNT(j)  (256  + 64 * (j))
#define XB_XSUB(j)  (1280 + 64 * (j))
#define XB_XGEN(j)  (2304 + 64 * (j))
#define XB_TOP      3328
#define XB_TOPGEN   3392
#define XCD_BAR_WORDS 3456
#define XB_SPIN_CAP (1u << 18)
DI unsigned xb_ld(unsigned* p)              { return __hip_atomic_load(p, __ATOMIC_RELAXED, __HIP_MEMORY_SCOPE_AGENT); }
DI unsigned xb_add(unsigned* p, unsigned v) { return __hip_atomic_fetch_add(p, v, __ATOMIC_RELAXED, __HIP_MEMORY_SCOPE_AGENT); }
DI unsigned xb_xcc_id() { return (unsigned)__builtin_amdgcn_s_getreg((3 << 11) | 20) & 0xFu; }
#define XB_SPIN(cond, bar) do { unsigned _sp = 0; while (cond) { __builtin_amdgcn_s_sleep(1); \
    if ((++_sp & 255u) == 0u) { if (xb_ld(&(bar)[XB_TMO])) break; if (_sp > XB_SPIN_CAP) { atomicAdd(&(bar)[XB_TMO], 1u); break; } } } } while (0)
struct XcdBarrier { unsigned* bar; unsigned x; volatile LAS unsigned* st; };
DI XcdBarrier xcd_barrier_post(unsigned* bar, volatile LAS unsigned* st) {
    XcdBarrier b; b.bar = bar; b.x = xb_xcc_id(); b.st = st;
    if (threadIdx.x == 0) (void)xb_add(&bar[XB_XCNT(b.x)], 1u);
    return b;
}
DI void xcd_barrier_complete(unsigned* bar, unsigned x, unsigned& nloc, unsigned& nx) {
    const unsigned G = gridDim.x * gridDim.y * gridDim.z;
    unsigned sum, cnt, mine, sp = 0u;
    for (;;) {
        sum = 0u; cnt = 0u; mine = 0u;
#pragma unroll
        for (unsigned j = 0; j < 16; ++j) { const unsigned c = xb_ld(&bar[XB_XCNT(j)]); sum += c; cnt += (c > 0u) ? 1u : 0u; mine = (j == x) ? c : mine; }
        if (sum == G) break;
        __builtin_amdgcn_s_sleep(1);
        if ((++sp & 255u) == 0u) { if (xb_ld(&bar[XB_TMO])) break; if (sp > XB_SPIN_CAP) { atomicAdd(&bar[XB_TMO], 1u); break; } }
    }
    nloc = mine > 0u ? mine : 1u; nx = cnt > 0u ? cnt : 1u;
}
DI void xcd_barrier(const XcdBarrier& b) {
    asm volatile("s_waitcnt vmcnt(0)" ::: "memory");
    __syncthreads();
    if (threadIdx.x == 0) {
        unsigned* bar = b.bar;
        __builtin_amdgcn_s_waitcnt(0);
        unsigned nloc = b.st[0], nx = b.st[1];
        if (nloc == 0u) { xcd_barrier_complete(bar, b.x, nloc, nx); b.st[0] = nloc; b.st[1] = nx; }
        const unsigned old = xb_add(&bar[XB_XSUB(b.x)], 1u);
        const unsigned gen = old / nloc;
        if (old + 1u == (gen + 1u) * nloc) {
            __builtin_amdgcn_fence(__ATOMIC_RELEASE, "agent");
            asm volatile("s_waitcnt vmcnt(0)" ::: "memory");
            const unsigned og = xb_add(&bar[XB_TOP], 1u);
            const unsigned tg = og / nx;
            if (og + 1u == (tg + 1u) * nx) xb_add(&bar[XB_TOPGEN], 1u);
            else XB_SPIN(xb_ld(&bar[XB_TOPGEN]) == tg, bar);
            __builtin_amdgcn_fence(__ATOMIC_ACQUIRE, "agent");
            xb_add(&bar[XB_XGEN(b.x)], 1u);
            asm volatile("s_waitcnt vmcnt(0)" ::: "memory");
        } else {
            XB_SPIN(xb_ld(&bar[XB_XGEN(b.x)]) == gen, bar);
            __builtin_amdgcn_fence(__ATOMIC_ACQUIRE, "agent");
            asm volatile("s_waitcnt vmcnt(0)" ::: "memory");
        }
    }
    __syncthreads();
}

enum { PH_PREP = 0, PH_G1, PH_G23, PH_HYP, PH_HYC, PH_QKPREP, PH_ATTN, PH_MIX, PH_G4, PH_G5, PH_G6, PH_G7, PH_COUNT };
DI void run_phase(const P& p, int ph, int dry = 0) {
    extern __shared__ __attribute__((aligned(16))) unsigned char shm[];
    switch (ph) {
        case PH_PREP: phase_prep(p, (LAS unsigned char*)shm); break;
        case PH_G1: phase_g1(p, (LAS unsigned char*)shm, dry); break;
#if NAIVE_HYENA
        case PH_G23: phase_g23(p, (LAS unsigned char*)shm); break;
#else
        case PH_G23: phase_g23(p, (LAS unsigned char*)shm); phase_hyena(p, (LAS unsigned char*)shm); break;
#endif
        case PH_QKPREP: phase_qkprep(p); break;
        case PH_HYP: phase_hy_prep_naive(p); break;
        case PH_HYC: phase_hy_conv_naive(p); break;
#if NAIVE_ATTN
        case PH_ATTN: phase_attn_naive(p); break;
#else
        case PH_ATTN: phase_attn(p, (LAS unsigned char*)shm); break;
#endif
        case PH_MIX: phase_mixprep(p, shm); break;
        case PH_G4: phase_g4(p, (LAS unsigned char*)shm, dry); break;
        case PH_G5: phase_g5(p, (LAS unsigned char*)shm); break;
        case PH_G6: phase_g6(p, (LAS unsigned char*)shm, dry); break;
        case PH_G7: phase_g7(p, (LAS unsigned char*)shm, dry); break;
    }
}
template <int PH> __global__ void __launch_bounds__(NTHREADS, 2) k_multi(P p) {
    run_phase(p, PH);
}
template <int PH> static void launch_phase(const P& p, int grid, hipStream_t stream) {
    static bool attr = false;
    if (!attr) { hipFuncSetAttribute((const void*)k_multi<PH>, hipFuncAttributeMaxDynamicSharedMemorySize, LDS_BYTES); attr = true; }
    hipLaunchKernelGGL(k_multi<PH>, dim3(grid), dim3(NTHREADS), LDS_BYTES, stream, p);
}
__global__ void __launch_bounds__(NTHREADS, 2) k_mega(P p) {
    cg::grid_group grid = cg::this_grid();
    extern __shared__ __attribute__((aligned(16))) unsigned char shm_top[];
    volatile LAS unsigned* st = (volatile LAS unsigned*)((LAS unsigned char*)shm_top + LDS_BYTES - 16);
    if (threadIdx.x == 0) { st[0] = 0u; st[1] = 0u; }
    __syncthreads();
    const XcdBarrier bar = xcd_barrier_post((unsigned*)(p.ws + WS_BAR), st);
#define GSYNC() xcd_barrier(bar)
#define RUNP(ph) do { run_phase(p, ph, 0); if (PROBE_REP == (ph)) { GSYNC(); run_phase(p, ph, 1); } } while (0)
    if (p.ws == nullptr) grid.sync();
    RUNP(PH_PREP); GSYNC();
    RUNP(PH_G1); GSYNC();
    RUNP(PH_G23); GSYNC();
    if (PROBE_REP == 100) { extern __shared__ __attribute__((aligned(16))) unsigned char shm_h[]; phase_hyena(p, (LAS unsigned char*)shm_h); GSYNC(); }
#if NAIVE_HYENA
    run_phase(p, PH_HYP); GSYNC();
    run_phase(p, PH_HYC); GSYNC();
#endif
    RUNP(PH_QKPREP); GSYNC();
    RUNP(PH_ATTN); GSYNC();
    RUNP(PH_MIX); GSYNC();
    RUNP(PH_G4); GSYNC();
    RUNP(PH_G5); GSYNC();
    RUNP(PH_G6); GSYNC();
    RUNP(PH_G7);
}

extern "C" void kernel_launch(void* const* d_in, const int* in_sizes, int n_in, void* d_out, int out_size, void* d_ws, size_t ws_size, hipStream_t stream) {
    static int grid = 0;
    if (grid == 0) {
        int dev = 0, cus = 0, per_cu = 0;
        hipGetDevice(&dev); hipDeviceGetAttribute(&cus, hipDeviceAttributeMultiprocessorCount, dev);
        if (cus <= 0) cus = 256;
        grid = cus;
#if N_LAUNCH_MODE == 1
        hipFuncSetAttribute((const void*)k_mega, hipFuncAttributeMaxDynamicSharedMemorySize, LDS_BYTES);
        hipOccupancyMaxActiveBlocksPerMultiprocessor(&per_cu, (const void*)k_mega, NTHREADS, LDS_BYTES);
        if (per_cu < 1) { fprintf(stderr, "kernel_launch: occupancy query says %d blocks/CU\n", per_cu); per_cu = 1; }
        grid = cus;
#endif
        if (ws_size < 256 * MiB) fprintf(stderr, "kernel_launch: workspace too small: %zu\n", ws_size);
    }
    P p{};
    const float** pp = (const float**)&p;
    for (int i = 0; i < 32; ++i) pp[i] = (const float*)d_in[i];
    p.out = (float*)d_out; p.ws = (unsigned char*)d_ws;
#if N_LAUNCH_MODE == 1
    hipMemsetAsync((unsigned char*)d_ws + WS_BAR, 0, XCD_BAR_WORDS * 4, stream);
    void* args[] = {&p};
    hipError_t e = hipLaunchCooperativeKernel((const void*)k_mega, dim3(grid), dim3(NTHREADS), args, LDS_BYTES, stream);
    if (e != hipSuccess) fprintf(stderr, "cooperative launch failed: %s (grid %d)\n", hipGetErrorString(e), grid);
#else
    launch_phase<PH_PREP>(p, grid, stream);
    launch_phase<PH_G1>(p, grid, stream);
    launch_phase<PH_G23>(p, grid, stream);
    launch_phase<PH_HYP>(p, grid, stream);
    launch_phase<PH_HYC>(p, grid, stream);
    launch_phase<PH_QKPREP>(p, grid, stream);
    launch_phase<PH_ATTN>(p, grid, stream);
    launch_phase<PH_MIX>(p, grid, stream);
    launch_phase<PH_G4>(p, grid, stream);
    launch_phase<PH_G5>(p, grid, stream);
    launch_phase<PH_G6>(p, grid, stream);
    launch_phase<PH_G7>(p, grid, stream);
#endif
}
```

Baseline: 812.9 us.

## Fold attention output RMSNorm into out-proj GEMM and drop mix phase barrier

The attention kernel now writes unnormalised outputs straight into the concatenated mix buffer and records per-head sums of squares. The out-projection GEMM rescales its accumulator mid-K by the per-row rsqrt, and pre-divides the residual init by the same factor so the residual add stays correct. The hyena transpose/normalise part of mixprep moves into the QK-prep phase, which removes one grid-wide barrier and a full read/write pass over the attention output. The cost is a mid-loop rescale inside the GEMM, a new stats buffer, and a relocated q-raw buffer, with some added rounding risk from the scale division.

```diff
diff --git a/kernel.hip b/kernel.hip
--- a/kernel.hip
+++ b/kernel.hip
@@ -55,6 +55,7 @@
 constexpr size_t WS_V = 205 * MiB;
 constexpr size_t WS_YHT = 221 * MiB;
 constexpr size_t WS_YATT = 237 * MiB;
+constexpr size_t WS_SSQAH = 253 * MiB;
 constexpr size_t WS_ACT = 141 * MiB;
 constexpr size_t WS_KRAW2 = WS_YATT;
 
@@ -149,6 +150,7 @@
         const char* nA = has_next ? (const char*)g.A + (size_t)nxt.pm * tstepA : cA; const char* nB = has_next ? (const char*)g.Bt + (size_t)nxt.pn * tstepB : cB;
         for (int t = 0; t < nt; t += 2) {
             const bool last = (t == nt - 2);
+            if constexpr (Epi::MIDSCALE) { if (t == Epi::MID_T) E.mid(acc, cur, wr, wc, fr, fq); }
             const char* a1 = cA + (size_t)(t + 1) * kstep;
             const char* a2 = last ? nA : cA + (size_t)(t + 2) * kstep; const char* b2 = last ? nB : cB + (size_t)(t + 2) * kstep;
             const char* a3 = a2 + kstep; const char* b3 = b2 + kstep;
@@ -203,6 +205,7 @@
 typedef f32x4 Acc[2][2][4][2];
 
 struct EpiProj {
+    static constexpr bool MIDSCALE = false;
     static constexpr bool PREFETCH = false;
     static constexpr bool INIT = false;
     bf16_t* projm; const float* rs1; float* ssq_q; float* ssq_kv; int dry;
@@ -229,6 +232,7 @@
     }
 };
 struct EpiHyT {
+    static constexpr bool MIDSCALE = false;
     static constexpr bool PREFETCH = false;
     static constexpr bool INIT = false;
     bf16_t* uhT; const float* rs1;
@@ -252,6 +256,7 @@
     }
 };
 struct EpiQ {
+    static constexpr bool MIDSCALE = false;
     static constexpr bool PREFETCH = false;
     static constexpr bool INIT = false;
     bf16_t* qraw; const float* ssq_q;
@@ -276,6 +281,7 @@
     }
 };
 struct EpiK {
+    static constexpr bool MIDSCALE = false;
     static constexpr bool PREFETCH = false;
     static constexpr bool INIT = false;
     bf16_t* kraw; const float* ssq_kv;
@@ -299,6 +305,7 @@
     }
 };
 struct EpiVT {
+    static constexpr bool MIDSCALE = false;
     static constexpr bool PREFETCH = false;
     static constexpr bool INIT = false;
     bf16_t* vt; const float* ssq_kv;
@@ -324,19 +331,34 @@
     }
 };
 struct EpiOut {
+    static constexpr bool MIDSCALE = true;
     static constexpr bool PREFETCH = false;
     static constexpr bool INIT = true;
-    const bf16_t* xb; bf16_t* x1b; float* ssq2; int dry;
+    static constexpr int MID_T = 8;
+    const bf16_t* xb; bf16_t* x1b; float* ssq2; const float* ssq_a; int dry;
+    DI void mid(Acc& acc, const pg8::Unit& u, int wr, int wc, int fr, int fq) const {
+        asm volatile("" : "+v"(fr), "+v"(fq));
+#pragma unroll
+        for (int ai = 0; ai < 2; ++ai)
+#pragma unroll
+            for (int m = 0; m < 4; ++m) { const f32x4* q = (const f32x4*)(ssq_a + (size_t)(u.pm * 256 + ai * 128 + wr * 64 + m * 16 + fr) * NH); const f32x4 q0 = q[0], q1 = q[1];
+                const float rs = rsqrtf(((q0[0] + q0[1]) + (q0[2] + q0[3]) + (q1[0] + q1[1]) + (q1[2] + q1[3])) * (1.0f / 512) + EPS);
+#pragma unroll
+                for (int bj = 0; bj < 2; ++bj)
+#pragma unroll
+                    for (int n = 0; n < 2; ++n) acc[ai][bj][m][n] *= rs; }
+    }
     DI void init(Acc& acc, const pg8::Unit& u, int wr, int wc, int fr, int fq) const {
         asm volatile("" : "+v"(fr), "+v"(fq));
 #pragma unroll
         for (int ai = 0; ai < 2; ++ai)
 #pragma unroll
-            for (int m = 0; m < 4; ++m) { const int row = u.pm * 256 + ai * 128 + wr * 64 + m * 16 + fr;
+            for (int m = 0; m < 4; ++m) { const int row = u.pm * 256 + ai * 128 + wr * 64 + m * 16 + fr; const f32x4* q = (const f32x4*)(ssq_a + (size_t)row * NH); const f32x4 q0 = q[0], q1 = q[1];
+                const float ir = sqrtf(((q0[0] + q0[1]) + (q0[2] + q0[3]) + (q1[0] + q1[1]) + (q1[2] + q1[3])) * (1.0f / 512) + EPS);
 #pragma unroll
                 for (int bj = 0; bj < 2; ++bj)
                     { const u32x4 w = *(const u32x4*)(xb + (size_t)row * DM + u.pn * 256 + bj * 128 + wc * 32 + 8 * fq);
-                        acc[ai][bj][m][0] = (f32x4){lo2f(w.x), hi2f(w.x), lo2f(w.y), hi2f(w.y)}; acc[ai][bj][m][1] = (f32x4){lo2f(w.z), hi2f(w.z), lo2f(w.w), hi2f(w.w)}; } }
+                        acc[ai][bj][m][0] = (f32x4){lo2f(w.x), hi2f(w.x), lo2f(w.y), hi2f(w.y)} * ir; acc[ai][bj][m][1] = (f32x4){lo2f(w.z), hi2f(w.z), lo2f(w.w), hi2f(w.w)} * ir; } }
     }
     DI void operator()(const Acc& acc, const pg8::Unit& u, int wr, int wc, int fr, int fq) const {
         asm volatile("" : "+v"(fr), "+v"(fq));
@@ -356,6 +378,7 @@
     }
 };
 struct EpiPle {
+    static constexpr bool MIDSCALE = false;
     static constexpr bool PREFETCH = false;
     static constexpr bool INIT = false;
     bf16_t* eraw; float* ssq_e; int dry;
@@ -378,6 +401,7 @@
 DI float dpp_prev16(float v) { return __builtin_bit_cast(float, __builtin_amdgcn_update_dpp(0, __builtin_bit_cast(int, v), 0x121, 0xf, 0xf, false)); }
 DI float dpp_next16(float v) { return __builtin_bit_cast(float, __builtin_amdgcn_update_dpp(0, __builtin_bit_cast(int, v), 0x12f, 0xf, 0xf, false)); }
 struct EpiFfn {
+    static constexpr bool MIDSCALE = false;
     static constexpr bool PREFETCH = true;
     static constexpr bool INIT = false;
     bf16_t* act; const float* ssq2; const float* cw; const float* cb; LAS float* slots;
@@ -443,6 +467,7 @@
     }
 };
 struct EpiDown {
+    static constexpr bool MIDSCALE = false;
     static constexpr bool PREFETCH = false;
     static constexpr bool INIT = true;
     const bf16_t* x1b; bf16_t* x2b; int dry;
@@ -474,6 +499,7 @@
     }
 };
 struct EpiGate {
+    static constexpr bool MIDSCALE = false;
     static constexpr bool PREFETCH = false;
     static constexpr bool INIT = false;
     float* out; const bf16_t* x2b; const bf16_t* eraw; const float* ssq_e; const float* gn; int dry;
@@ -545,7 +571,7 @@
     }
     { u32x4* z = (u32x4*)(ws + WS_WIN + (size_t)INW * DM * 2); const int n16 = (INWP - INW) * DM * 2 / 16;
       for (int i = bid * NTHREADS + tid; i < n16; i += nb * NTHREADS) z[i] = (u32x4){0u, 0u, 0u, 0u}; }
-    { float* st = (float*)(ws + WS_STATS) + MTOK; for (int i = bid * NTHREADS + tid; i < 4 * MTOK; i += nb * NTHREADS) st[i] = 0.f; }
+    { float* st = (float*)(ws + WS_STATS) + MTOK; for (int i = bid * NTHREADS + tid; i < 5 * MTOK; i += nb * NTHREADS) st[i] = 0.f; }
     { bf16_t* xb = (bf16_t*)(ws + WS_X); float* rs1 = (float*)(ws + WS_STATS);
       for (int row0 = (bid * 8 + wid) * 4; row0 < MTOK; row0 += nb * 32) {
           f32x4 v[4][4];
@@ -626,7 +652,7 @@
 DI void phase_qkprep(const P& p) {
     const int bid = o_bid(), nb = o_nb(), lane = o_tid() & 63, wid = o_tid() >> 6;
     unsigned char* ws = p.ws;
-    const bf16_t* qraw = (const bf16_t*)p.out; const bf16_t* kraw = (const bf16_t*)(ws + WS_KRAW2); const bf16_t* projm = (const bf16_t*)(ws + WS_Y);
+    const bf16_t* qraw = (const bf16_t*)((const unsigned char*)p.out + 32 * MiB); const bf16_t* kraw = (const bf16_t*)(ws + WS_KRAW2); const bf16_t* projm = (const bf16_t*)(ws + WS_Y);
     bf16_t* Qh = (bf16_t*)(ws + WS_Q); bf16_t* Kh = (bf16_t*)(ws + WS_K);
     const int h = lane >> 3, sub = lane & 7;
     const float qscale = 0.10206207261596575f * 1.4426950408889634f;
@@ -681,28 +707,14 @@
 DI void phase_mixprep(const P& p, unsigned char* shm) {
     const int bid = o_bid(), nb = o_nb(), tid = o_tid(), lane = tid & 63, wid = tid >> 6;
     unsigned char* ws = p.ws;
-    const bf16_t* yatt = (const bf16_t*)(ws + WS_YATT); const bf16_t* yhT = (const bf16_t*)(ws + WS_YHT); bf16_t* ymix = (bf16_t*)p.out;
+    const bf16_t* yhT = (const bf16_t*)(ws + WS_YHT); bf16_t* ymix = (bf16_t*)p.out;
     bf16_t* tile = (bf16_t*)shm;
     float* part = (float*)(shm + 512 * 66 * 2);
     for (int t0 = bid; t0 < MTOK / 64; t0 += nb) {
         const int m0 = t0 * 64;
-        u32x4 ar[8], hr[8];
-#pragma unroll
-        for (int i = 0; i < 8; ++i) ar[i] = *(const u32x4*)(yatt + (size_t)(m0 + wid + 8 * i) * 512 + lane * 8);
+        u32x4 hr[8];
 #pragma unroll
         for (int i = 0; i < 8; ++i) { const int idx = tid + NTHREADS * i, c = idx >> 3, q = idx & 7; hr[i] = *(const u32x4*)(yhT + (size_t)c * MTOK + m0 + q * 8); }
-#pragma unroll
-        for (int i = 0; i < 8; ++i) {
-            const size_t row = m0 + wid + 8 * i; const u32x4 a = ar[i];
-            float v[8] = {lo2f(a.x), hi2f(a.x), lo2f(a.y), hi2f(a.y), lo2f(a.z), hi2f(a.z), lo2f(a.w), hi2f(a.w)}; float ss = 0.f;
-#pragma unroll
-            for (int k = 0; k < 8; ++k) ss += v[k] * v[k];
-#pragma unroll
-            for (int o = 32; o >= 1; o >>= 1) ss += __shfl_xor(ss, o);
-            const float rs = rsqrtf(ss * (1.0f / 512) + EPS);
-            u32x4 w; w.x = pkbf(v[0] * rs, v[1] * rs); w.y = pkbf(v[2] * rs, v[3] * rs); w.z = pkbf(v[4] * rs, v[5] * rs); w.w = pkbf(v[6] * rs, v[7] * rs);
-            *(u32x4*)(ymix + row * DM + lane * 8) = w;
-        }
 #pragma unroll
         for (int i = 0; i < 8; ++i) { const int idx = tid + NTHREADS * i, c = idx >> 3, q = idx & 7; const u32x4 a = hr[i];
             unsigned* d = (unsigned*)(tile + c * 66 + q * 8); d[0] = a.x; d[1] = a.y; d[2] = a.z; d[3] = a.w; }
@@ -740,7 +752,7 @@
     unsigned char* ws = p.ws; float* st = (float*)(ws + WS_STATS);
     { pg8::Gemm g{(const bf16_t*)(ws + WS_Y), (const bf16_t*)(ws + WS_WUQ), QL, MLAW, 64, 3, 256, 64};
       pg8::StaticOrder S; S.init(g.nM, g.nN, o_nb(), o_bid());
-      EpiQ E{(bf16_t*)p.out, st + MTOK};
+      EpiQ E{(bf16_t*)((unsigned char*)p.out + 32 * MiB), st + MTOK};
       pg8::gemm_phase(shm, g, S, E); }
     { pg8::Gemm g{(const bf16_t*)(ws + WS_Y) + QL, (const bf16_t*)(ws + WS_WUKV), KVL, MLAW, 64, 2, 256, 64};
       pg8::StaticOrder S; S.init(g.nM, g.nN, o_nb(), (o_bid() + 64) % o_nb());
@@ -755,7 +767,7 @@
     unsigned char* ws = p.ws; float* st = (float*)(ws + WS_STATS);
     { pg8::Gemm g{(const bf16_t*)p.out, (const bf16_t*)(ws + WS_WOUT), DM, DM, 64, 4, 256, 64};
       pg8::StaticOrder S; S.init(g.nM, g.nN, o_nb(), o_bid());
-      EpiOut E{(const bf16_t*)(ws + WS_X), (bf16_t*)(ws + WS_Y + 4096), st + 3 * MTOK, dry};
+      EpiOut E{(const bf16_t*)(ws + WS_X), (bf16_t*)(ws + WS_Y + 4096), st + 3 * MTOK, (const float*)(ws + WS_SSQAH), dry};
       pg8::gemm_phase(shm, g, S, E); }
     { pg8::Gemm g{(const bf16_t*)(ws + WS_PB), (const bf16_t*)(ws + WS_WPLE), PLE, PLE, 64, 4, 256, 64};
       pg8::StaticOrder S; S.init(g.nM, g.nN, o_nb(), o_bid());
@@ -790,7 +802,8 @@
     const int tid = o_tid(), lane = tid & 63, wid = tid >> 6, l31 = lane & 31, hl = lane >> 5;
     const int bid = o_bid(), nb = o_nb();
     const bf16_t* Qg = (const bf16_t*)(p.ws + WS_Q); const bf16_t* Kg = (const bf16_t*)(p.ws + WS_K); const bf16_t* Vg = (const bf16_t*)(p.ws + WS_V);
-    bf16_t* Y = (bf16_t*)(p.ws + WS_YATT);
+    bf16_t* Y = (bf16_t*)p.out;
+    float* ssq_ah = (float*)(p.ws + WS_SSQAH);
     const int kl0 = (tid / 12) * AT_KRS + (tid % 12) * 16, kl1 = ((512 + tid) / 12) * AT_KRS + ((512 + tid) % 12) * 16;
     const int vdv = tid >> 3, vpart = tid & 7, vl = vdv * AT_VRS + vpart * 16;
     for (int item = bid; item < 256; item += nb) {
@@ -842,7 +855,8 @@
                 for (int i = 1; i < 16; ++i) mx = fmaxf(mx, S[0][qb][i]);
 #pragma unroll
                 for (int i = 0; i < 16; ++i) mx = fmaxf(mx, S[1][qb][i]);
-                { const auto r = __builtin_amdgcn_permlane32_swap(__builtin_bit_cast(unsigned, mx), __builtin_bit_cast(unsigned, mx), false, false);
+                { float mx2 = mx; asm volatile("" : "+v"(mx2));
+                  const auto r = __builtin_amdgcn_permlane32_swap(__builtin_bit_cast(unsigned, mx), __builtin_bit_cast(unsigned, mx2), false, false);
                   mx = fmaxf(__builtin_bit_cast(float, r[0]), __builtin_bit_cast(float, r[1])); }
                 { const float rel = mx - mrow[qb]; const bool need = (it == 0) ? (fabsf(rel) > 8.0f) : (rel > 8.0f);
                   if (__builtin_amdgcn_ballot_w64(need) != 0ull) {
@@ -891,7 +905,15 @@
 #pragma unroll
         for (int qb = 0; qb < 2; ++qb) {
             const float lt = lsum[qb] + __shfl_xor(lsum[qb], 32), inv = 1.0f / lt;
-            bf16_t* dst = Y + ((size_t)b * SEQ + q0 + 64 * wid + 32 * qb + l31) * 512 + h * VD;
+            const int orow = b * SEQ + q0 + 64 * wid + 32 * qb + l31;
+            bf16_t* dst = Y + (size_t)orow * DM + h * VD;
+            { float ss = 0.f;
+#pragma unroll
+              for (int dvb = 0; dvb < 2; ++dvb)
+#pragma unroll
+                  for (int i = 0; i < 16; ++i) { const float v = O[dvb][qb][i] * inv; ss += v * v; }
+              ss += __shfl_xor(ss, 32);
+              if (hl == 0) ssq_ah[(size_t)orow * NH + h] = ss; }
 #pragma unroll
             for (int dvb = 0; dvb < 2; ++dvb)
 #pragma unroll
@@ -1101,7 +1123,7 @@
 #else
         case PH_G23: phase_g23(p, (LAS unsigned char*)shm); phase_hyena(p, (LAS unsigned char*)shm); break;
 #endif
-        case PH_QKPREP: phase_qkprep(p); break;
+        case PH_QKPREP: phase_qkprep(p); phase_mixprep(p, shm); break;
         case PH_HYP: phase_hy_prep_naive(p); break;
         case PH_HYC: phase_hy_conv_naive(p); break;
 #if NAIVE_ATTN
@@ -1109,7 +1131,7 @@
 #else
         case PH_ATTN: phase_attn(p, (LAS unsigned char*)shm); break;
 #endif
-        case PH_MIX: phase_mixprep(p, shm); break;
+        case PH_MIX: break;
         case PH_G4: phase_g4(p, (LAS unsigned char*)shm, dry); break;
         case PH_G5: phase_g5(p, (LAS unsigned char*)shm); break;
         case PH_G6: phase_g6(p, (LAS unsigned char*)shm, dry); break;
@@ -1144,7 +1166,6 @@
 #endif
     RUNP(PH_QKPREP); GSYNC();
     RUNP(PH_ATTN); GSYNC();
-    RUNP(PH_MIX); GSYNC();
     RUNP(PH_G4); GSYNC();
     RUNP(PH_G5); GSYNC();
     RUNP(PH_G6); GSYNC();
```

Result: no change. 804.0 us (-1.1%).
